# Performance work log

Measured on AMD Instinct MI355X. Metric: run time of the kernel, lower is better.

Reference implementation:

```python
"""Bidirectional hybrid encoder trunk: DEPTH post-norm (DeepNorm) layers.

Each layer: one combined input projection of the residual stream x (B,S,D) whose
columns are partitioned among three parallel head groups, which all read the same
(post-normalised) stream:
  A) differential softmax attention, 4 heads (rotary, theta=10000), width 512
  B) FNet Fourier mixing, 4 channel groups of 64: Re(2-D DFT over (positions,
     group channels)) followed by a per-group linear map, width 256
  C) bidirectional gated linear attention (GLA, chunked), 4 heads, width 256;
     one forward and one backward scan with separate low-rank decay gates, summed
Group outputs are concatenated (512+256+256 = D) into ONE output projection, then
x <- LayerNorm(alpha*x + mixer(x)); x <- LayerNorm(alpha*x + SwiGLU(x)).
Input x: (BATCH, SEQ, D_MODEL) float32. Output: (BATCH, SEQ, D_MODEL).
"""
import math
import jax, jax.numpy as jnp
from jax import lax
import numpy as np

D_MODEL = 1024
BATCH = 8
SEQ = 2048
DEPTH = 2

DIFF_HEADS = 4
DIFF_QK_DIM = D_MODEL // 16
DIFF_V_DIM = 2 * DIFF_QK_DIM
DIFF_WIDTH = DIFF_HEADS * DIFF_V_DIM
DIFF_QK_COLS = DIFF_HEADS * 2 * DIFF_QK_DIM
Q_BLOCK = 128
ROPE_THETA = 10000.0
FOURIER_GROUPS = 4
FOURIER_GROUP_DIM = D_MODEL // 16
FOURIER_WIDTH = FOURIER_GROUPS * FOURIER_GROUP_DIM
GLA_HEADS = 4
GLA_V_DIM = D_MODEL // 16
GLA_K_DIM = GLA_V_DIM // 2
GLA_WIDTH = GLA_HEADS * GLA_V_DIM
GLA_K_COLS = GLA_HEADS * GLA_K_DIM
GLA_GATE_RANK = 16
GLA_GATE_TAU = 16.0
GLA_CHUNK = 64
IN_WIDTH = 3 * DIFF_QK_COLS + FOURIER_WIDTH + 2 * GLA_K_COLS + 2 * GLA_WIDTH + 2 * GLA_GATE_RANK
MIX_WIDTH = DIFF_WIDTH + FOURIER_WIDTH + GLA_WIDTH
FFN_HIDDEN = ((math.ceil(8 * D_MODEL / 3) + 255) // 256) * 256
DEEPNORM_ALPHA = (2 * DEPTH) ** 0.25
DEEPNORM_BETA = (8 * DEPTH) ** -0.25
LN_EPS = 1e-5


def layer_norm(x, g, b):
    xf = x.astype(jnp.float32)
    mu = jnp.mean(xf, axis=-1, keepdims=True)
    var = jnp.mean(jnp.square(xf - mu), axis=-1, keepdims=True)
    y = (xf - mu) * lax.rsqrt(var + LN_EPS)
    return (y * g.astype(jnp.float32) + b.astype(jnp.float32)).astype(x.dtype)


def rms_norm(x, g):
    xf = x.astype(jnp.float32)
    y = xf * lax.rsqrt(jnp.mean(jnp.square(xf), axis=-1, keepdims=True) + LN_EPS)
    return (y * g.astype(jnp.float32)).astype(x.dtype)


def rope_tables(seq_len, dim):
    pos = jnp.arange(seq_len, dtype=jnp.float32)
    inv_freq = ROPE_THETA ** (-jnp.arange(0, dim, 2, dtype=jnp.float32) / dim)
    ang = pos[:, None] * inv_freq[None, :]
    return jnp.cos(ang), jnp.sin(ang)


def apply_rope(t, cos, sin):
    tf = t.astype(jnp.float32)
    half = tf.shape[-1] // 2
    t1, t2 = tf[..., :half], tf[..., half:]
    c = cos[None, :, None, None, :]
    s = sin[None, :, None, None, :]
    return jnp.concatenate([t1 * c - t2 * s, t2 * c + t1 * s], axis=-1).astype(t.dtype)


def split_in_proj(h):
    sizes = (DIFF_QK_COLS, DIFF_QK_COLS, DIFF_WIDTH, FOURIER_WIDTH,
             GLA_K_COLS, GLA_K_COLS, GLA_WIDTH, GLA_WIDTH, 2 * GLA_GATE_RANK)
    idx = np.cumsum(sizes)[:-1].tolist()
    return jnp.split(h, idx, axis=-1)


def diff_attention(q, k, v, lam_params, lam_init, g, cos, sin):
    B, S, _ = q.shape
    qh = apply_rope(q.reshape(B, S, DIFF_HEADS, 2, DIFF_QK_DIM), cos, sin)
    kh = apply_rope(k.reshape(B, S, DIFF_HEADS, 2, DIFF_QK_DIM), cos, sin)
    vh = v.reshape(B, S, DIFF_HEADS, DIFF_V_DIM)
    lp = lam_params.astype(jnp.float32)
    lam = jnp.exp(jnp.sum(lp[0] * lp[1])) - jnp.exp(jnp.sum(lp[2] * lp[3])) + lam_init
    scale = DIFF_QK_DIM ** -0.5
    nb = S // Q_BLOCK
    qb = jnp.moveaxis(qh.reshape(B, nb, Q_BLOCK, DIFF_HEADS, 2, DIFF_QK_DIM), 1, 0)

    def block(qi):
        s = jnp.einsum('bqhmd,bkhmd->bhmqk', qi, kh,
                       preferred_element_type=jnp.float32) * scale
        p = jax.nn.softmax(s, axis=-1)
        a = p[:, :, 0] - lam * p[:, :, 1]
        return jnp.einsum('bhqk,bkhe->bqhe', a.astype(vh.dtype), vh)

    o = lax.map(block, qb)
    o = jnp.moveaxis(o, 0, 1).reshape(B, S, DIFF_HEADS, DIFF_V_DIM)
    o = rms_norm(o, g) * (1.0 - lam_init)
    return o.reshape(B, S, DIFF_WIDTH)


def fourier_mix(u, w):
    B, S, _ = u.shape
    uf = u.astype(jnp.float32).reshape(B, S, FOURIER_GROUPS, FOURIER_GROUP_DIM)
    z = jnp.fft.fft2(uf, axes=(1, 3), norm='ortho').real
    y = jnp.einsum('bsgc,gce->bsge', z.astype(u.dtype), w)
    return y.reshape(B, S, FOURIER_WIDTH)


def gla_causal_chunked(q, k, v, g):
    B, H, S, dk = q.shape
    dv = v.shape[-1]
    C = GLA_CHUNK
    N = S // C
    q = q.reshape(B, H, N, C, dk)
    k = k.reshape(B, H, N, C, dk)
    v = v.reshape(B, H, N, C, dv)
    b = lax.cumsum(g.reshape(B, H, N, C, dk), axis=3)
    q_t = q * jnp.exp(b)
    k_t = k * jnp.exp(-b)
    mask = jnp.tril(jnp.ones((C, C), jnp.float32))
    a = jnp.einsum('bhncd,bhned->bhnce', q_t, k_t) * mask
    o_intra = jnp.einsum('bhnce,bhnev->bhncv', a, v)
    b_last = b[:, :, :, -1:, :]
    chunk_kv = jnp.einsum('bhncd,bhncv->bhndv', k * jnp.exp(b_last - b), v)
    chunk_decay = jnp.exp(b_last[:, :, :, 0, :])

    def step(state, inp):
        dec, kv = inp
        return dec[..., None] * state + kv, state

    init = jnp.zeros((B, H, dk, dv), jnp.float32)
    _, s_prev = lax.scan(step, init, (jnp.moveaxis(chunk_decay, 2, 0),
                                      jnp.moveaxis(chunk_kv, 2, 0)))
    s_prev = jnp.moveaxis(s_prev, 0, 2)
    o_inter = jnp.einsum('bhncd,bhndv->bhncv', q_t, s_prev)
    return (o_intra + o_inter).reshape(B, H, S, dv)


def gla_bidirectional(q, k, v, r, z, w2, b2, g):
    B, S, _ = q.shape

    def heads(t, d):
        return t.astype(jnp.float32).reshape(B, S, GLA_HEADS, d).transpose(0, 2, 1, 3)

    qh = heads(q, GLA_K_DIM) * GLA_K_DIM ** -0.5
    kh = heads(k, GLA_K_DIM)
    vh = heads(v, GLA_V_DIM)
    zz = z.astype(jnp.float32).reshape(B, S, 2, GLA_GATE_RANK)
    logit = jnp.einsum('bsdr,drk->dbsk', zz, w2.astype(jnp.float32)) \
        + b2.astype(jnp.float32)[:, None, None, :]
    log_a = jax.nn.log_sigmoid(logit) / GLA_GATE_TAU
    ga_f = heads(log_a[0], GLA_K_DIM)
    ga_b = heads(log_a[1], GLA_K_DIM)
    flip = lambda t: jnp.flip(t, axis=2)
    o_f = gla_causal_chunked(qh, kh, vh, ga_f)
    o_b = flip(gla_causal_chunked(flip(qh), flip(kh), flip(vh), flip(ga_b)))
    o = (o_f + o_b).transpose(0, 2, 1, 3)
    gate = jax.nn.silu(r.astype(jnp.float32)).reshape(B, S, GLA_HEADS, GLA_V_DIM)
    o = rms_norm(o, g) * gate
    return o.reshape(B, S, GLA_WIDTH).astype(q.dtype)


def hybrid_mixer(x, w_in, lam_params, lam_init, diff_g, fourier_w, gla_w2, gla_b2,
                 gla_g, w_out, cos, sin):
    h = jnp.einsum('bsd,de->bse', x, w_in)
    dq, dk, dv, fu, gq, gk, gv, gr, gz = split_in_proj(h)
    o_diff = diff_attention(dq, dk, dv, lam_params, lam_init, diff_g, cos, sin)
    o_four = fourier_mix(fu, fourier_w)
    o_gla = gla_bidirectional(gq, gk, gv, gr, gz, gla_w2, gla_b2, gla_g)
    o = jnp.concatenate([o_diff, o_four.astype(o_diff.dtype), o_gla.astype(o_diff.dtype)], axis=-1)
    return jnp.einsum('bse,ed->bsd', o, w_out)


def swiglu_ffn(x, w_gate, w_up, w_down):
    hg = jnp.einsum('bsd,df->bsf', x, w_gate)
    hu = jnp.einsum('bsd,df->bsf', x, w_up)
    return jnp.einsum('bsf,fd->bsd', jax.nn.silu(hg) * hu, w_down)


def setup_inputs(seed: int = 0) -> dict:
    key = jax.random.key(seed)
    ks = jax.random.split(key, 16)
    f32 = jnp.float32
    nrm = lambda k, shape: jax.random.normal(k, shape, f32)
    x = nrm(ks[0], (BATCH, SEQ, D_MODEL))
    col_scale = jnp.concatenate([
        jnp.ones((2 * DIFF_QK_COLS,), f32),
        jnp.full((DIFF_WIDTH,), DEEPNORM_BETA, f32),
        jnp.ones((FOURIER_WIDTH + 2 * GLA_K_COLS,), f32),
        jnp.full((GLA_WIDTH,), DEEPNORM_BETA, f32),
        jnp.ones((GLA_WIDTH + 2 * GLA_GATE_RANK,), f32)])
    w_in = nrm(ks[1], (DEPTH, D_MODEL, IN_WIDTH)) * (D_MODEL ** -0.5) * col_scale
    diff_lambda = nrm(ks[2], (DEPTH, 4, DIFF_QK_DIM)) * 0.1
    diff_norm_g = 1.0 + 0.02 * nrm(ks[3], (DEPTH, DIFF_V_DIM))
    fourier_w = nrm(ks[4], (DEPTH, FOURIER_GROUPS, FOURIER_GROUP_DIM, FOURIER_GROUP_DIM)) \
        * (FOURIER_GROUP_DIM ** -0.5)
    gla_gate_w2 = nrm(ks[5], (DEPTH, 2, GLA_GATE_RANK, GLA_K_COLS)) * (GLA_GATE_RANK ** -0.5)
    gla_gate_b2 = 0.1 * nrm(ks[6], (DEPTH, 2, GLA_K_COLS))
    gla_norm_g = 1.0 + 0.02 * nrm(ks[7], (DEPTH, GLA_V_DIM))
    w_out = nrm(ks[8], (DEPTH, MIX_WIDTH, D_MODEL)) * (MIX_WIDTH ** -0.5) * DEEPNORM_BETA
    ln1_g = 1.0 + 0.02 * nrm(ks[9], (DEPTH, D_MODEL))
    ln1_b = 0.02 * nrm(ks[10], (DEPTH, D_MODEL))
    ffn_w_gate = nrm(ks[11], (DEPTH, D_MODEL, FFN_HIDDEN)) * (D_MODEL ** -0.5)
    ffn_w_up = nrm(ks[12], (DEPTH, D_MODEL, FFN_HIDDEN)) * (D_MODEL ** -0.5)
    ffn_w_down = nrm(ks[13], (DEPTH, FFN_HIDDEN, D_MODEL)) * (FFN_HIDDEN ** -0.5) * DEEPNORM_BETA
    ln2_g = 1.0 + 0.02 * nrm(ks[14], (DEPTH, D_MODEL))
    ln2_b = 0.02 * nrm(ks[15], (DEPTH, D_MODEL))
    return {"x": x, "w_in": w_in, "diff_lambda": diff_lambda, "diff_norm_g": diff_norm_g,
            "fourier_w": fourier_w, "gla_gate_w2": gla_gate_w2, "gla_gate_b2": gla_gate_b2,
            "gla_norm_g": gla_norm_g, "w_out": w_out, "ln1_g": ln1_g, "ln1_b": ln1_b,
            "ffn_w_gate": ffn_w_gate, "ffn_w_up": ffn_w_up, "ffn_w_down": ffn_w_down,
            "ln2_g": ln2_g, "ln2_b": ln2_b}


def reference(x, w_in, diff_lambda, diff_norm_g, fourier_w, gla_gate_w2, gla_gate_b2,
              gla_norm_g, w_out, ln1_g, ln1_b, ffn_w_gate, ffn_w_up, ffn_w_down,
              ln2_g, ln2_b):
    cos, sin = rope_tables(x.shape[1], DIFF_QK_DIM)
    for l in range(DEPTH):
        lam_init = 0.8 - 0.6 * math.exp(-0.3 * l)
        m = hybrid_mixer(x, w_in[l], diff_lambda[l], lam_init, diff_norm_g[l], fourier_w[l],
                         gla_gate_w2[l], gla_gate_b2[l], gla_norm_g[l], w_out[l], cos, sin)
        x = layer_norm(DEEPNORM_ALPHA * x + m.astype(x.dtype), ln1_g[l], ln1_b[l])
        f = swiglu_ffn(x, ffn_w_gate[l], ffn_w_up[l], ffn_w_down[l])
        x = layer_norm(DEEPNORM_ALPHA * x + f.astype(x.dtype), ln2_g[l], ln2_b[l])
    return x
```

## Files before the change

### kernel.hip

```cpp
#include <hip/hip_runtime.h>
#include <cstdint>
#include <cstdio>
#include <cmath>

typedef unsigned short bf16_t;
namespace cfg {
constexpr int B = 8, S = 2048, D = 1024, T = B * S, L = 2;
constexpr int INW = 2592, NIN = 3072, FF = 2816, NGU = 2 * FF;
constexpr float ALPHA = 1.41421356237309515f;
constexpr float EPS = 1e-5f;
constexpr float QSCALE = 0.125f * 1.4426950408889634f;
constexpr float GQSCALE = 0.17677669529663687f;
constexpr size_t MiB = 1u << 20;
constexpr size_t WS_CTL = 0;
constexpr size_t WS_VEC = 1 * MiB;
constexpr size_t V_ROPEC = WS_VEC, V_ROPES = WS_VEC + 256 * 1024, V_MF = WS_VEC + 512 * 1024;
constexpr size_t V_C1IN = WS_VEC + 768 * 1024, V_C2IN = V_C1IN + 24 * 1024, V_C1GU = V_C2IN + 24 * 1024, V_C2GU = V_C1GU + 44 * 1024;
constexpr size_t WS_WIN = 2 * MiB, WS_WOUT = 14 * MiB, WS_WGU = 18 * MiB, WS_WDN = 40 * MiB, WS_TAB = 51 * MiB;
constexpr size_t SZ_WIN = 6 * MiB, SZ_WOUT = 2 * MiB, SZ_WGU = 11 * MiB, SZ_WDN = 5632 * 1024;
constexpr size_t WS_XB = 67 * MiB;
constexpr size_t WS_Y1 = 99 * MiB, WS_Q = 99 * MiB, WS_K = 115 * MiB, WS_V = 131 * MiB, WS_XT = 147 * MiB;
constexpr size_t WS_ACT = 163 * MiB, WS_GQK = 163 * MiB, WS_GV = 171 * MiB, WS_GR = 179 * MiB, WS_GL = 187 * MiB, WS_OC = 203 * MiB, WS_OF = 235 * MiB;
constexpr size_t WSB_GQK = WS_ACT, WSB_GV = WS_ACT + 1 * MiB, WSB_GR = WS_ACT + 2 * MiB, WSB_GL = WS_ACT + 3 * MiB, WSB_OC = WS_ACT + 5 * MiB, WSB_OF = WS_ACT + 9 * MiB;
constexpr size_t DLT_GQK = 10 * MiB, DLT_GV = 10 * MiB, DLT_GR = 10 * MiB, DLT_GL = 9 * MiB, DLT_OC = 7 * MiB, DLT_OF = 9 * MiB;
constexpr size_t WS_ST1 = 251 * MiB, WS_ST2 = 253 * MiB, WS_DEC = 255 * MiB, WS_END = 256 * MiB;
}
using namespace cfg;

__device__ __forceinline__ float bf2f(bf16_t v) { return __uint_as_float((unsigned)v << 16); }
__device__ __forceinline__ bf16_t f2bf(float f) { unsigned u = __float_as_uint(f); return (bf16_t)((u + 0x7fffu + ((u >> 16) & 1u)) >> 16); }


template <int M> __device__ __forceinline__ float xadd(float v) {
    if constexpr (M == 32) { auto r = __builtin_amdgcn_permlane32_swap(__float_as_uint(v), __float_as_uint(v), false, false); return __uint_as_float(r[0]) + __uint_as_float(r[1]); }
    else return v + __int_as_float(__builtin_amdgcn_ds_swizzle(__float_as_int(v), (M << 10) | 0x1f));
}
struct RowStat { float mu, rstd; };
__device__ __forceinline__ RowStat row_stat(const float* ST, int row) {
    float s = 0.f, ss = 0.f;
    for (int i = 0; i < 8; ++i) { const float4 a = *(const float4*)(ST + (size_t)row * 32 + 4 * i); s += a.x + a.z; ss += a.y + a.w; }
    const float mu = s * (1.f / 1024.f); const float var = ss * (1.f / 1024.f) - mu * mu;
    RowStat r; r.mu = mu; r.rstd = rsqrtf(fmaxf(var, 0.f) + EPS); return r;
}
namespace pg8 {
#define PG8_LAS __attribute__((address_space(3)))
typedef unsigned short bf16_t;
typedef short bf16x8 __attribute__((ext_vector_type(8)));
typedef float f32x4 __attribute__((ext_vector_type(4)));
typedef unsigned u32x4 __attribute__((ext_vector_type(4)));
constexpr int BM = 256, BK = 64, HALF = 128, HTB = HALF * BK * 2  , STAGE_BYTES = 8 * HTB, NXCD = 8, WGM = 8;

__host__ __device__ __forceinline__ int lds_byte(int r, int c) { const int st = (r >> 4) * 2 + (c >> 5), rr = r & 15, cc = c & 31, ob = rr * 64 + cc * 2; return st * 1024 + (ob ^ (((ob >> 9) & 1) << 5)); }
__host__ __device__ __forceinline__ void stage_rc(int b, int& R, int& C) { const int st = b / 1024, sb = b % 1024, swz = sb ^ (((sb >> 9) & 1) << 5); R = (st >> 1) * 16 + swz / 64; C = (st & 1) * 32 + (swz % 64) / 2; }
__host__ __device__ __forceinline__ int perm32(int rho) { const int n = rho >> 4, i = rho & 15; return 8 * (i >> 2) + 4 * n + (i & 3); }

struct Unit { int pm, pn; };
struct Gemm { const bf16_t* A; const bf16_t* Bt; int M, N, K; };

struct StaticOrder {
    int nM, nN, nwg, G, c;
    __host__ __device__ void init(int M, int N, int G_, int c_) { nM = M / BM; nN = N / BM; nwg = nM * nN; G = G_; c = c_; }
    __host__ __device__ bool next(int i, Unit& u) const {
        const long L = (long)i * G + c; if (L >= nwg) return false;
        int wgid = (int)L; { const int q = nwg / NXCD, r = nwg % NXCD, xcd = wgid % NXCD, off = wgid / NXCD; wgid = (xcd < r ? xcd * (q + 1) : r * (q + 1) + (xcd - r) * q) + off; }
        const int nig = WGM * nN, gid = wgid / nig, fm = gid * WGM, gsz = (nM - fm) < WGM ? (nM - fm) : WGM;
        u.pm = fm + ((wgid % nig) % gsz); u.pn = (wgid % nig) / gsz; return true;
    }
    __device__ __forceinline__ void a_ready(const Unit&) const {}
    __device__ __forceinline__ void done(const Unit&) const {}
};
template <class Epi, class Sched, bool ALIGN_EPI = false, bool SP2 = false>
__device__ __forceinline__ void gemm_phase(PG8_LAS unsigned char* lds, const Gemm g, const Sched& S, const Epi& E) {
    int tid_o = threadIdx.x; asm volatile("" : "+v"(tid_o));
    const int tid = tid_o, wid = __builtin_amdgcn_readfirstlane(tid >> 6), lane = tid & 63, wr = wid >> 2, wc = wid & 3, fr = lane & 15, fq = lane >> 4;
    const int K = g.K, nt = K / BK;
    unsigned voffA[2], voffB[2];
#pragma unroll
    for (int i = 0; i < 2; ++i) { int R, C; stage_rc(tid * 16 + i * 8192, R, C); const int Rb = Epi::PERM ? ((R & ~31) + perm32(R & 31)) : R;
        voffA[i] = (unsigned)(R * K + C) * 2u; voffB[i] = (unsigned)(Rb * K + C) * 2u; }
    const size_t kstep = (size_t)(BK * 2);
    const size_t hstep = (size_t)HALF * K * 2;
    const size_t tstep = 2 * hstep;
    const unsigned ldsw = (unsigned)wid * 1024u;
    const int aoff = lds_byte(wr * 64 + fr, fq * 8), boff = lds_byte(wc * 32 + fr, fq * 8);
#define PG8_SA(b, h) (((b) * 2 + (h)) * HTB)
#define PG8_SB(b, h) ((4 + (b) * 2 + (h)) * HTB)
#define PG8_STAGE(bufoff, gbase, voff) do { _Pragma("unroll") for (int _i = 0; _i < 2; ++_i) \
        __builtin_amdgcn_global_load_lds((const unsigned*)((const char*)(gbase) + (voff)[_i]), (PG8_LAS unsigned*)(lds + (bufoff) + ldsw + _i * 8192), 16, 0, 0); } while (0)
#define PG8_LDA(dst, b, h) do { _Pragma("unroll") for (int m = 0; m < 4; ++m) _Pragma("unroll") for (int k = 0; k < 2; ++k) dst[m][k] = *(const PG8_LAS bf16x8*)(lds + PG8_SA(b, h) + aoff + m * 2048 + k * 1024); } while (0)
#define PG8_LDB(dst, b, h) do { _Pragma("unroll") for (int n = 0; n < 2; ++n) _Pragma("unroll") for (int k = 0; k < 2; ++k) dst[n][k] = *(const PG8_LAS bf16x8*)(lds + PG8_SB(b, h) + boff + n * 2048 + k * 1024); } while (0)
#define PG8_MMA(ai, bj, At, Bt) do { __builtin_amdgcn_s_setprio(1); _Pragma("unroll") for (int m = 0; m < 4; ++m) _Pragma("unroll") for (int n = 0; n < 2; ++n) _Pragma("unroll") for (int k = 0; k < 2; ++k) \
        acc[ai][bj][m][n] = __builtin_amdgcn_mfma_f32_16x16x32_bf16(Bt[n][k], At[m][k], acc[ai][bj][m][n], 0, 0, 0); __builtin_amdgcn_s_setprio(0); } while (0)
#define PG8_WAIT_V(n) asm volatile("s_waitcnt vmcnt(" #n ")" ::: "memory")
#define PG8_WAIT_L(n) asm volatile("s_waitcnt lgkmcnt(" #n ")" ::: "memory")
#define PG8_BAR __builtin_amdgcn_s_barrier()
#define PG8_SCHED __builtin_amdgcn_sched_barrier(0)
    Unit cur, nxt; int ui = 0;
    if (!S.next(0, cur)) return;
    f32x4 acc[2][2][4][2];
#pragma unroll
    for (int a = 0; a < 2; ++a)
#pragma unroll
        for (int b = 0; b < 2; ++b)
#pragma unroll
            for (int m = 0; m < 4; ++m)
#pragma unroll
                for (int n = 0; n < 2; ++n) acc[a][b][m][n] = (f32x4){0.f, 0.f, 0.f, 0.f};
    bf16x8 At[4][2], B0[2][2], B1[2][2];
    const char* cA = (const char*)g.A + (size_t)cur.pm * tstep; const char* cB = (const char*)g.Bt + (size_t)cur.pn * tstep;
    S.a_ready(cur);
    if constexpr (SP2) {
        PG8_STAGE(PG8_SB(0, 0), cB, voffB); PG8_STAGE(PG8_SB(0, 1), cB + hstep, voffB); PG8_STAGE(PG8_SA(0, 0), cA, voffA); PG8_STAGE(PG8_SA(0, 1), cA + hstep, voffA);
        if (wr == 1) PG8_BAR;
        PG8_WAIT_V(2); PG8_BAR;
        PG8_STAGE(PG8_SB(1, 0), cB + kstep, voffB); PG8_STAGE(PG8_SA(1, 0), cA + kstep, voffA); PG8_STAGE(PG8_SB(1, 1), cB + hstep + kstep, voffB);
        PG8_WAIT_V(6); PG8_BAR;
    } else {
        PG8_STAGE(PG8_SB(0, 0), cB, voffB); PG8_STAGE(PG8_SA(0, 0), cA, voffA); PG8_STAGE(PG8_SB(0, 1), cB + hstep, voffB); PG8_STAGE(PG8_SA(0, 1), cA + hstep, voffA);
        if (wr == 1) PG8_BAR;
        PG8_WAIT_V(4); PG8_BAR;
        PG8_STAGE(PG8_SB(1, 0), cB + kstep, voffB); PG8_STAGE(PG8_SA(1, 0), cA + kstep, voffA); PG8_STAGE(PG8_SB(1, 1), cB + hstep + kstep, voffB);
        PG8_WAIT_V(6); PG8_BAR;
    }
    for (;;) {
        const bool has_next = S.next(ui + 1, nxt);
        const char* nA = has_next ? (const char*)g.A + (size_t)nxt.pm * tstep : cA; const char* nB = has_next ? (const char*)g.Bt + (size_t)nxt.pn * tstep : cB;
        for (int t = 0; t < nt; t += 2) {
            const bool last = (t == nt - 2);
            const char* a1 = cA + (size_t)(t + 1) * kstep;
            const char* a2 = last ? nA : cA + (size_t)(t + 2) * kstep; const char* b2 = last ? nB : cB + (size_t)(t + 2) * kstep;
            const char* a3 = a2 + kstep; const char* b3 = b2 + kstep;
            if (last && has_next) S.a_ready(nxt);
            if constexpr (SP2) {
            PG8_LDB(B0, 0, 0); PG8_LDB(B1, 0, 1); PG8_SCHED; PG8_LDA(At, 0, 0); PG8_STAGE(PG8_SA(1, 1), a1 + hstep, voffA);
            PG8_WAIT_V(8); PG8_WAIT_L(0); PG8_BAR; PG8_MMA(0, 0, At, B0); PG8_MMA(0, 1, At, B1); PG8_BAR; PG8_SCHED;
            PG8_LDA(At, 0, 1); PG8_STAGE(PG8_SB(0, 0), b2, voffB); PG8_STAGE(PG8_SB(0, 1), b2 + hstep, voffB); PG8_STAGE(PG8_SA(0, 0), a2, voffA);
            PG8_WAIT_V(8); PG8_WAIT_L(0); PG8_BAR; PG8_MMA(1, 0, At, B0); PG8_MMA(1, 1, At, B1); PG8_BAR; PG8_SCHED;
            PG8_LDB(B0, 1, 0); PG8_LDB(B1, 1, 1); PG8_SCHED; PG8_LDA(At, 1, 0); PG8_STAGE(PG8_SA(0, 1), a2 + hstep, voffA);
            PG8_WAIT_V(8); PG8_WAIT_L(0); PG8_BAR; PG8_MMA(0, 0, At, B0); PG8_MMA(0, 1, At, B1); PG8_BAR; PG8_SCHED;
            PG8_LDA(At, 1, 1); PG8_STAGE(PG8_SB(1, 0), b3, voffB); PG8_STAGE(PG8_SB(1, 1), b3 + hstep, voffB); PG8_STAGE(PG8_SA(1, 0), a3, voffA);
            PG8_WAIT_V(8); PG8_WAIT_L(0); PG8_BAR; PG8_MMA(1, 0, At, B0); PG8_MMA(1, 1, At, B1); PG8_BAR; PG8_SCHED;
            } else {
            PG8_LDB(B0, 0, 0); PG8_SCHED; PG8_LDA(At, 0, 0); PG8_STAGE(PG8_SA(1, 1), a1 + hstep, voffA);
            PG8_WAIT_L(8); PG8_BAR; PG8_WAIT_L(0); PG8_MMA(0, 0, At, B0); PG8_BAR; PG8_SCHED;
            PG8_LDB(B1, 0, 1); PG8_STAGE(PG8_SB(0, 0), b2, voffB);
            PG8_BAR; PG8_WAIT_L(0); PG8_MMA(0, 1, At, B1); PG8_BAR;
            PG8_LDA(At, 0, 1); PG8_STAGE(PG8_SA(0, 0), a2, voffA);
            PG8_BAR; PG8_WAIT_L(0); PG8_MMA(1, 0, At, B0); PG8_BAR; PG8_SCHED;
            PG8_STAGE(PG8_SB(0, 1), b2 + hstep, voffB);
            PG8_WAIT_V(6); PG8_BAR; PG8_MMA(1, 1, At, B1); PG8_BAR;
            PG8_LDB(B0, 1, 0); PG8_SCHED; PG8_LDA(At, 1, 0); PG8_STAGE(PG8_SA(0, 1), a2 + hstep, voffA);
            PG8_WAIT_L(8); PG8_BAR; PG8_WAIT_L(0); PG8_MMA(0, 0, At, B0); PG8_BAR; PG8_SCHED;
            PG8_LDB(B1, 1, 1); PG8_STAGE(PG8_SB(1, 0), b3, voffB);
            PG8_BAR; PG8_WAIT_L(0); PG8_MMA(0, 1, At, B1); PG8_BAR;
            PG8_LDA(At, 1, 1); PG8_STAGE(PG8_SA(1, 0), a3, voffA);
            PG8_BAR; PG8_WAIT_L(0); PG8_MMA(1, 0, At, B0); PG8_BAR; PG8_SCHED;
            PG8_STAGE(PG8_SB(1, 1), b3 + hstep, voffB);
            PG8_WAIT_V(6); PG8_BAR; PG8_MMA(1, 1, At, B1); PG8_BAR;
            }
        }
        if constexpr (ALIGN_EPI) { if (wr == 0) PG8_BAR; }
        if constexpr (!Epi::AFTER_DRAIN) { E(acc, cur, wr, wc, fr, fq); S.done(cur); }
        if (!has_next) break;
#pragma unroll
        for (int a = 0; a < 2; ++a)
#pragma unroll
            for (int b = 0; b < 2; ++b)
#pragma unroll
                for (int m = 0; m < 4; ++m)
#pragma unroll
                    for (int n = 0; n < 2; ++n) acc[a][b][m][n] = (f32x4){0.f, 0.f, 0.f, 0.f};
        cur = nxt; cA = nA; cB = nB; ++ui;
        if constexpr (ALIGN_EPI) { if (wr == 1) PG8_BAR; }
    }
    PG8_WAIT_V(0);
    if constexpr (!ALIGN_EPI) { if (wr == 0) PG8_BAR; }
    PG8_BAR;
    if constexpr (Epi::AFTER_DRAIN) { E.fused(acc, cur, wr, wc, fr, fq, lds, wid, lane); S.done(cur); }
#undef PG8_SA
#undef PG8_SB
#undef PG8_STAGE
#undef PG8_LDA
#undef PG8_LDB
#undef PG8_MMA
#undef PG8_WAIT_V
#undef PG8_WAIT_L
#undef PG8_BAR
#undef PG8_SCHED
}
}
namespace pg8 {
__device__ __forceinline__ unsigned cvt_pk_bf16(float lo, float hi) { unsigned r; asm volatile("v_cvt_pk_bf16_f32 %0, %1, %2" : "=v"(r) : "v"(lo), "v"(hi)); return r; }
__device__ __forceinline__ void st8(bf16_t* p, const f32x4 a, const f32x4 b) { u32x4 w; w.x = cvt_pk_bf16(a[0], a[1]); w.y = cvt_pk_bf16(a[2], a[3]); w.z = cvt_pk_bf16(b[0], b[1]); w.w = cvt_pk_bf16(b[2], b[3]); *(u32x4*)p = w; }
__device__ __forceinline__ void st8nt(bf16_t* p, const f32x4 a, const f32x4 b) { u32x4 w; w.x = cvt_pk_bf16(a[0], a[1]); w.y = cvt_pk_bf16(a[2], a[3]); w.z = cvt_pk_bf16(b[0], b[1]); w.w = cvt_pk_bf16(b[2], b[3]); __builtin_nontemporal_store(w, (u32x4*)p); }
struct RS { float a, b; };
struct StatLd { f32x4 x, y; };
__device__ __forceinline__ StatLd stat_load(const float* ST, int row, int fq) { const f32x4* p = (const f32x4*)(ST + (size_t)row * 32 + fq * 8); StatLd r; r.x = p[0]; r.y = p[1]; return r; }
__device__ __forceinline__ RS stat_fin(const StatLd& t) {
    float s = (t.x[0] + t.x[2]) + (t.y[0] + t.y[2]), ss = (t.x[1] + t.x[3]) + (t.y[1] + t.y[3]);
    s = xadd<16>(s); ss = xadd<16>(ss); s = xadd<32>(s); ss = xadd<32>(ss);
    const float mu = s * (1.f / 1024.f), var = ss * (1.f / 1024.f) - mu * mu, rstd = rsqrtf(fmaxf(var, 0.f) + cfg::EPS);
    RS r; r.a = rstd; r.b = -rstd * mu; return r;
}
__device__ __forceinline__ RS row_stat16(const float* ST, int row, int fq) { return stat_fin(stat_load(ST, row, fq)); }
__device__ __forceinline__ float fsilu(float x) { return x * __builtin_amdgcn_rcpf(1.f + __expf(-x)); }
__device__ __forceinline__ float flogsig16(float x) { return (fminf(x, 0.f) - __logf(1.f + __expf(-fabsf(x)))) * (1.f / 16.f); }

struct FEpiIn {
    static constexpr bool PERM = true, AFTER_DRAIN = false;
    unsigned char* ws; const float* b2; int l; const PG8_LAS float* rsl;
    struct RowLd { f32x4 rc[2], rsn[2]; };
    template <int KIND> __device__ __forceinline__ RowLd load_row(int row, const float (&invf)[8]) const {
        RowLd r;
        if constexpr (KIND == 0) { const float pos = (float)(row & 2047);
#pragma unroll
            for (int e = 0; e < 8; ++e) { const float ang = pos * invf[e]; double rv = (double)ang * 0.15915494309189535; rv -= floor(rv); const float rev = (float)rv;
                r.rc[e >> 2][e & 3] = __builtin_amdgcn_cosf(rev); r.rsn[e >> 2][e & 3] = __builtin_amdgcn_sinf(rev); } }
        return r;
    }
    template <int KIND> __device__ __forceinline__ void rows(const f32x4 (&acc)[2][2][4][2], const Unit& u, int wr, int wc, int fr, int fq) const {
        const int pn = u.pn, cw = 32 * wc + 8 * fq, row0 = u.pm * BM + 64 * wr + fr;
        const bool st = l != 0;
        f32x4 k1[2][2], k2[2][2], bias[2][2];
        const float qs = __uint_as_float(__builtin_amdgcn_readfirstlane(__float_as_uint(pn < 2 ? cfg::QSCALE : 1.f)));
        float invf[8];
        if constexpr (KIND == 0) {
#pragma unroll
            for (int e = 0; e < 8; ++e) invf[e] = exp2f(-(float)(8 * fq + e) * (13.287712379549449f / 32.f)); }
        RowLd cur = load_row<KIND>(row0, invf), nxt;
        if (st) {
#pragma unroll
            for (int bj = 0; bj < 2; ++bj)
#pragma unroll
                for (int n = 0; n < 2; ++n) {
                    if constexpr (KIND == 2) {
                        const float* fp = (const float*)(ws + cfg::V_MF) + (size_t)(l * 8) * 512 + (pn - 6) * 256 + cw + 128 * bj + 4 * n;
                        k1[bj][n] = (*(const f32x4*)fp + *(const f32x4*)(fp + 1024)) + (*(const f32x4*)(fp + 2048) + *(const f32x4*)(fp + 3072));
                        k2[bj][n] = (*(const f32x4*)(fp + 512) + *(const f32x4*)(fp + 1536)) + (*(const f32x4*)(fp + 2560) + *(const f32x4*)(fp + 3584));
                    } else { const float* c1 = (const float*)(ws + cfg::V_C1IN) + l * cfg::NIN + pn * 256 + cw; const float* c2 = (const float*)(ws + cfg::V_C2IN) + l * cfg::NIN + pn * 256 + cw;
                        k1[bj][n] = *(const f32x4*)(c1 + 128 * bj + 4 * n); k2[bj][n] = *(const f32x4*)(c2 + 128 * bj + 4 * n); } } }
        if constexpr (KIND == 6) {
#pragma unroll
            for (int bj = 0; bj < 2; ++bj)
#pragma unroll
                for (int n = 0; n < 2; ++n) bias[bj][n] = *(const f32x4*)(b2 + 128 * bj + cw + 4 * n); }
#pragma unroll
        for (int i = 0; i < 8; ++i) {
            const int ai = i >> 2, m = i & 3, row = row0 + 128 * ai + 16 * m, pos = row & 2047;
            if (i < 7) nxt = load_row<KIND>(row0 + 128 * ((i + 1) >> 2) + 16 * ((i + 1) & 3), invf);
            f32x4 v[2][2];
            if (st) { typedef float f32x2 __attribute__((ext_vector_type(2))); const f32x2 t2 = *(const PG8_LAS f32x2*)(rsl + 2 * (128 * ai + 64 * wr + 16 * m + fr)); RS rs; rs.a = t2[0]; rs.b = t2[1];
#pragma unroll
                for (int bj = 0; bj < 2; ++bj)
#pragma unroll
                    for (int n = 0; n < 2; ++n) v[bj][n] = rs.a * acc[ai][bj][m][n] + (rs.b * k1[bj][n] + k2[bj][n]);
            } else {
#pragma unroll
                for (int bj = 0; bj < 2; ++bj)
#pragma unroll
                    for (int n = 0; n < 2; ++n) v[bj][n] = acc[ai][bj][m][n]; }
            if constexpr (KIND == 0) {
                f32x4 a0 = v[0][0] * cur.rc[0] - v[1][0] * cur.rsn[0], a1 = v[0][1] * cur.rc[1] - v[1][1] * cur.rsn[1];
                f32x4 b0 = v[1][0] * cur.rc[0] + v[0][0] * cur.rsn[0], b1 = v[1][1] * cur.rc[1] + v[0][1] * cur.rsn[1];
                a0 = a0 * qs; a1 = a1 * qs; b0 = b0 * qs; b1 = b1 * qs;
                bf16_t* dst = (bf16_t*)(ws + (pn < 2 ? cfg::WS_Q : cfg::WS_K)) + (size_t)row * 512 + (4 * (pn & 1) + wc) * 64 + 8 * fq;
                st8(dst, a0, a1); st8(dst + 32, b0, b1);
            } else if constexpr (KIND == 1) {
                bf16_t* dst = (bf16_t*)(ws + cfg::WS_V) + (size_t)row * 512 + (pn - 4) * 256 + cw; st8(dst, v[0][0], v[0][1]); st8(dst + 128, v[1][0], v[1][1]);
            } else if constexpr (KIND == 2) {
                bf16_t* dst = (bf16_t*)(ws + cfg::WS_TAB) + (size_t)row * 512 + (pn - 6) * 256 + cw; st8(dst, v[0][0], v[0][1]); st8(dst + 128, v[1][0], v[1][1]);
            } else if constexpr (KIND == 3) {
                bf16_t* dst = (bf16_t*)(ws + cfg::WSB_GQK + (size_t)(u.pm >> 3) * cfg::DLT_GQK) + (size_t)row * 256 + cw; st8(dst, v[0][0] * cfg::GQSCALE, v[0][1] * cfg::GQSCALE); st8(dst + 128, v[1][0], v[1][1]);
            } else if constexpr (KIND == 4) {
                bf16_t* dst = (bf16_t*)(ws + cfg::WSB_GV + (size_t)(u.pm >> 3) * cfg::DLT_GV) + (size_t)row * 256 + cw; st8(dst, v[0][0], v[0][1]); st8(dst + 128, v[1][0], v[1][1]);
            } else if constexpr (KIND == 5) {
                bf16_t* dst = (bf16_t*)(ws + cfg::WSB_GR + (size_t)(u.pm >> 3) * cfg::DLT_GR) + (size_t)row * 256 + cw;
#pragma unroll
                for (int bj = 0; bj < 2; ++bj) { f32x4 x0 = v[bj][0], x1 = v[bj][1];
#pragma unroll
                    for (int e = 0; e < 4; ++e) { x0[e] = fsilu(x0[e]); x1[e] = fsilu(x1[e]); } st8(dst + 128 * bj, x0, x1); }
            } else {
                float* dst = (float*)(ws + cfg::WSB_GL + (size_t)(u.pm >> 3) * cfg::DLT_GL) + (size_t)row * 256 + cw;
#pragma unroll
                for (int bj = 0; bj < 2; ++bj)
#pragma unroll
                    for (int n = 0; n < 2; ++n) { f32x4 x = v[bj][n] + bias[bj][n];
#pragma unroll
                        for (int e = 0; e < 4; ++e) x[e] = flogsig16(x[e]); *(f32x4*)(dst + 128 * bj + 4 * n) = x; }
            }
            if (i < 7) cur = nxt;
        }
    }
    __device__ __forceinline__ void operator()(const f32x4 (&acc)[2][2][4][2], const Unit& u, int wr, int wc, int fr, int fq) const {
        asm volatile("" : "+v"(fr), "+v"(fq));
        unsigned zo = 0u; asm volatile("" : "+s"(zo)); FEpiIn me = *this; me.ws = ws + zo;
        const int pn = u.pn;
        if (pn < 4) me.rows<0>(acc, u, wr, wc, fr, fq); else if (pn < 6) me.rows<1>(acc, u, wr, wc, fr, fq); else if (pn < 8) me.rows<2>(acc, u, wr, wc, fr, fq);
        else if (pn == 8) me.rows<3>(acc, u, wr, wc, fr, fq); else if (pn == 9) me.rows<4>(acc, u, wr, wc, fr, fq); else if (pn == 10) me.rows<5>(acc, u, wr, wc, fr, fq); else me.rows<6>(acc, u, wr, wc, fr, fq);
    }
};
struct FEpiRes {
    static constexpr bool PERM = true, AFTER_DRAIN = false;
    const PG8_LAS float* stprev;
    const float* g; const float* bb; bf16_t* XB; float* ST;
    struct RowLd { u32x4 xb[2]; };
    __device__ __forceinline__ RowLd load_row(int row, int col0, int fq) const {
        RowLd r; const size_t off = (size_t)row * 1024 + col0;
        r.xb[0] = *(const u32x4*)(XB + off); r.xb[1] = *(const u32x4*)(XB + off + 128);
        return r;
    }
    __device__ __forceinline__ void operator()(const f32x4 (&acc)[2][2][4][2], const Unit& u, int wr, int wc, int fr, int fq) const {
        asm volatile("" : "+v"(fr), "+v"(fq));
        const int col0 = u.pn * BM + 32 * wc + 8 * fq, row0 = u.pm * BM + 64 * wr + fr;
        f32x4 gv[2][2], bv[2][2];
        RowLd cur = load_row(row0, col0, fq), nxt;
        if (stprev) {
#pragma unroll
            for (int bj = 0; bj < 2; ++bj)
#pragma unroll
                for (int n = 0; n < 2; ++n) { gv[bj][n] = *(const f32x4*)(g + col0 + 128 * bj + 4 * n); bv[bj][n] = *(const f32x4*)(bb + col0 + 128 * bj + 4 * n); } }
#pragma unroll
        for (int i = 0; i < 8; ++i) { const int ai = i >> 2, m = i & 3, row = row0 + 128 * ai + 16 * m; const size_t off = (size_t)row * 1024 + col0;
            if (i < 7) nxt = load_row(row0 + 128 * ((i + 1) >> 2) + 16 * ((i + 1) & 3), col0, fq);
            RS rs; rs.a = 1.f; rs.b = 0.f; if (stprev) { typedef float f32x2 __attribute__((ext_vector_type(2))); const f32x2 t2 = *(const PG8_LAS f32x2*)(stprev + 2 * (128 * ai + 64 * wr + 16 * m + fr)); rs.a = t2[0]; rs.b = t2[1]; }
            float s = 0.f, ss = 0.f;
#pragma unroll
            for (int bj = 0; bj < 2; ++bj) { f32x4 y[2];
#pragma unroll
                for (int n = 0; n < 2; ++n) { const unsigned w0 = cur.xb[bj][2 * n], w1 = cur.xb[bj][2 * n + 1];
                    f32x4 x = (f32x4){__uint_as_float(w0 << 16), __uint_as_float(w0 & 0xffff0000u), __uint_as_float(w1 << 16), __uint_as_float(w1 & 0xffff0000u)};
                    if (stprev) x = (rs.a * x + rs.b) * gv[bj][n] + bv[bj][n];
                    y[n] = cfg::ALPHA * x + acc[ai][bj][m][n];
                    s += (y[n][0] + y[n][1]) + (y[n][2] + y[n][3]); ss += (y[n][0] * y[n][0] + y[n][1] * y[n][1]) + (y[n][2] * y[n][2] + y[n][3] * y[n][3]); }
                st8nt(XB + off + 128 * bj, y[0], y[1]); }
            s = xadd<16>(s); ss = xadd<16>(ss); s = xadd<32>(s); ss = xadd<32>(ss);
            if (fq == 0) { typedef float f32x2 __attribute__((ext_vector_type(2))); *(f32x2*)(ST + (size_t)row * 32 + (u.pn * 4 + wc) * 2) = (f32x2){s, ss}; }
            if (i < 7) cur = nxt; }
    }
};
struct FEpiGU {
    static constexpr bool PERM = true, AFTER_DRAIN = false;
    const PG8_LAS float* rsl;
    const float* c1; const float* c2; bf16_t* ACT;
    __device__ __forceinline__ void operator()(const f32x4 (&acc)[2][2][4][2], const Unit& u, int wr, int wc, int fr, int fq) const {
        asm volatile("" : "+v"(fr), "+v"(fq));
        const int cw = 32 * wc + 8 * fq, row0 = u.pm * BM + 64 * wr + fr; const float* c1p = c1 + u.pn * 256 + cw; const float* c2p = c2 + u.pn * 256 + cw;
        typedef float f32x2 __attribute__((ext_vector_type(2)));
        f32x4 k1[2][2], k2[2][2];
#pragma unroll
        for (int bj = 0; bj < 2; ++bj)
#pragma unroll
            for (int n = 0; n < 2; ++n) { k1[bj][n] = *(const f32x4*)(c1p + 128 * bj + 4 * n); k2[bj][n] = *(const f32x4*)(c2p + 128 * bj + 4 * n); }
#pragma unroll
        for (int i = 0; i < 8; ++i) { const int ai = i >> 2, m = i & 3; const f32x2 rs = *(const PG8_LAS f32x2*)(rsl + 2 * (128 * ai + 64 * wr + 16 * m + fr)); f32x4 a[2];
#pragma unroll
            for (int n = 0; n < 2; ++n) { const f32x4 hg = rs[0] * acc[ai][0][m][n] + (rs[1] * k1[0][n] + k2[0][n]), hu = rs[0] * acc[ai][1][m][n] + (rs[1] * k1[1][n] + k2[1][n]);
#pragma unroll
                for (int e = 0; e < 4; ++e) a[n][e] = fsilu(hg[e]) * hu[e]; }
            st8nt(ACT + (size_t)(row0 + 128 * ai + 16 * m) * cfg::FF + 128 * u.pn + cw, a[0], a[1]); }
    }
};
struct FEpiFour {
    static constexpr bool PERM = true, AFTER_DRAIN = false;
    bf16_t* OC;
    __device__ __forceinline__ void operator()(const f32x4 (&acc)[2][2][4][2], const Unit& u, int wr, int wc, int fr, int fq) const {
        asm volatile("" : "+v"(fr), "+v"(fq));
        const int cw = 32 * wc + 8 * fq;
#pragma unroll
        for (int ai = 0; ai < 2; ++ai)
#pragma unroll
            for (int m = 0; m < 4; ++m) { const int row = u.pm * BM + 128 * ai + 64 * wr + 16 * m + fr; bf16_t* dst = OC + (size_t)(u.pn * 2048 + row) * 1024 + 512 + cw;
                st8(dst, acc[ai][0][m][0], acc[ai][0][m][1]); st8(dst + 128, acc[ai][1][m][0], acc[ai][1][m][1]); }
    }
};
}
namespace att {
using bf16x8 = __attribute__((ext_vector_type(8))) short;
using s16x4  = __attribute__((ext_vector_type(4))) short;
using f32x16 = __attribute__((ext_vector_type(16))) float;
using u32x4  = __attribute__((ext_vector_type(4))) unsigned;
constexpr int NW = 8, QBLK = 32, KVBLK = 64, LD = 512, NT = cfg::S / KVBLK;
constexpr int SHM_V = KVBLK * 128 * 2, SHM_K = KVBLK * 128 * 2, SHM_X = 2 * SHM_V + 2 * SHM_K, SHM_ATTN = SHM_X + NW * 64 * 4;
constexpr float THRL = 6.0f;
#define ATT_KSWZ(row, colB) ((row) * 256 + ((colB) ^ (((row) & 7) << 4)))
#define ATT_SBAR() __builtin_amdgcn_sched_barrier(0)
__device__ __forceinline__ int crow(int r, int hi) { return (r & 3) + 8 * (r >> 2) + 4 * hi; }
__device__ __forceinline__ unsigned cvtpk(float lo, float hi) { unsigned r; asm volatile("v_cvt_pk_bf16_f32 %0, %1, %2" : "=v"(r) : "v"(lo), "v"(hi)); return r; }
__device__ __forceinline__ void softmaxP(f32x16& p0, f32x16& p1, float& m_reg, float& l_reg, f32x16& negm, float& alpha, bool first, bf16x8& pa0, bf16x8& pa1, bf16x8& pa2, bf16x8& pa3) {
#define ATT_M3(a, b, c) fmaxf(fmaxf(a, b), c)
  const float t0 = ATT_M3(p0[0], p0[1], p0[2]), t1 = ATT_M3(p0[3], p0[4], p0[5]), t2 = ATT_M3(p0[6], p0[7], p0[8]), t3 = ATT_M3(p0[9], p0[10], p0[11]), t4 = ATT_M3(p0[12], p0[13], p0[14]);
  const float t5 = ATT_M3(p0[15], p1[0], p1[1]), t6 = ATT_M3(p1[2], p1[3], p1[4]), t7 = ATT_M3(p1[5], p1[6], p1[7]), t8 = ATT_M3(p1[8], p1[9], p1[10]), t9 = ATT_M3(p1[11], p1[12], p1[13]);
  const float u0 = ATT_M3(t0, t1, t2), u1 = ATT_M3(t3, t4, t5), u2 = ATT_M3(t6, t7, t8), u3 = ATT_M3(t9, p1[14], p1[15]);
  float pmax = fmaxf(fmaxf(u0, u1), fmaxf(u2, u3));
#undef ATT_M3
  { auto rr = __builtin_amdgcn_permlane32_swap(__float_as_uint(pmax), __float_as_uint(pmax), false, false); pmax = fmaxf(__uint_as_float(rr[0]), __uint_as_float(rr[1])); }
  const float thr = first ? -3.0e38f : THRL;
  if (__builtin_expect(__all(pmax <= thr), 1)) { alpha = 1.f; }
  else { const float dl = first ? pmax : fmaxf(pmax, 0.f); alpha = first ? 0.f : __builtin_amdgcn_exp2f(-dl); m_reg += dl;
#pragma unroll
    for (int r = 0; r < 16; ++r) { p0[r] -= dl; p1[r] -= dl; negm[r] -= dl; } }
#pragma unroll
  for (int r = 0; r < 16; ++r) p0[r] = __builtin_amdgcn_exp2f(p0[r]);
#pragma unroll
  for (int r = 0; r < 16; ++r) p1[r] = __builtin_amdgcn_exp2f(p1[r]);
  { float q0 = p0[0] + p1[0], q1 = p0[1] + p1[1], q2 = p0[2] + p1[2], q3 = p0[3] + p1[3];
#pragma unroll
    for (int r = 4; r < 16; r += 4) { q0 += p0[r] + p1[r]; q1 += p0[r + 1] + p1[r + 1]; q2 += p0[r + 2] + p1[r + 2]; q3 += p0[r + 3] + p1[r + 3]; }
    float ps = (q0 + q1) + (q2 + q3);
    auto rr = __builtin_amdgcn_permlane32_swap(__float_as_uint(ps), __float_as_uint(ps), false, false); ps = __uint_as_float(rr[0]) + __uint_as_float(rr[1]);
    l_reg = l_reg * alpha + ps; }
#define ATT_PK4(P, BASE, OUT) do { u32x4 w = {cvtpk(P[BASE + 0], P[BASE + 1]), cvtpk(P[BASE + 2], P[BASE + 3]), cvtpk(P[BASE + 4], P[BASE + 5]), cvtpk(P[BASE + 6], P[BASE + 7])}; \
    OUT = *reinterpret_cast<bf16x8*>(&w); } while (0)
  ATT_PK4(p0, 0, pa0); ATT_PK4(p0, 8, pa1); ATT_PK4(p1, 0, pa2); ATT_PK4(p1, 8, pa3);
#undef ATT_PK4
}
template <int OFF> __device__ __forceinline__ bf16x8 k_read(int ka) { bf16x8 r; asm volatile("ds_read_b128 %0, %1 offset:%2" : "=&v"(r) : "v"(ka), "i"(OFF) : "memory"); return r; }
template <int KB> __device__ __forceinline__ void k_load2(bf16x8* kf, int ka0, int ka1) {
  kf[0] = k_read<KB * SHM_K>(ka0); kf[1] = k_read<KB * SHM_K + 8192>(ka0); kf[2] = k_read<KB * SHM_K>(ka1); kf[3] = k_read<KB * SHM_K + 8192>(ka1);
}
__device__ __forceinline__ void qk_mma2(f32x16& p0, f32x16& p1, const bf16x8* kf, bf16x8 q0, bf16x8 q1) {
  p0 = __builtin_amdgcn_mfma_f32_32x32x16_bf16(kf[0], q0, p0, 0, 0, 0); p1 = __builtin_amdgcn_mfma_f32_32x32x16_bf16(kf[1], q0, p1, 0, 0, 0);
  p0 = __builtin_amdgcn_mfma_f32_32x32x16_bf16(kf[2], q1, p0, 0, 0, 0); p1 = __builtin_amdgcn_mfma_f32_32x32x16_bf16(kf[3], q1, p1, 0, 0, 0);
}
__device__ __forceinline__ int v_st(int k, int c) { return ((k >> 3) * 4 + (c >> 5)) * 512 + ((k & 7) * 32 + (c & 31)) * 2; }
__device__ __forceinline__ int v_rd_base(int lane) { return ((lane & 3) << 3) | (((lane >> 2) & 3) << 6) | (((lane >> 4) & 1) << 5) | (((lane >> 5) & 1) << 8); }
constexpr int v_rd_off(int d0, int ks, int half) { return d0 * 512 + ks * 4096 + half * 2048; }
template <int OFF> __device__ __forceinline__ s16x4 tr_read(int vb) { s16x4 r; asm volatile("ds_read_b64_tr_b16 %0, %1 offset:%2" : "=&v"(r) : "v"(vb), "i"(OFF) : "memory"); return r; }
struct VF { s16x4 l[4], h[4]; };
template <int KS> __device__ __forceinline__ void vf_load(VF& f, int vb) {
  f.l[0] = tr_read<v_rd_off(0, KS, 0)>(vb); f.h[0] = tr_read<v_rd_off(0, KS, 1)>(vb); f.l[1] = tr_read<v_rd_off(1, KS, 0)>(vb); f.h[1] = tr_read<v_rd_off(1, KS, 1)>(vb);
  f.l[2] = tr_read<v_rd_off(2, KS, 0)>(vb); f.h[2] = tr_read<v_rd_off(2, KS, 1)>(vb); f.l[3] = tr_read<v_rd_off(3, KS, 0)>(vb); f.h[3] = tr_read<v_rd_off(3, KS, 1)>(vb);
}
__device__ __forceinline__ void pv_step(f32x16* o, bf16x8 pa, const VF& f) {
#define ATT_PK(L, H) (bf16x8){L[0], L[1], L[2], L[3], H[0], H[1], H[2], H[3]}
  o[0] = __builtin_amdgcn_mfma_f32_32x32x16_bf16(pa, ATT_PK(f.l[0], f.h[0]), o[0], 0, 0, 0);
  o[1] = __builtin_amdgcn_mfma_f32_32x32x16_bf16(pa, ATT_PK(f.l[1], f.h[1]), o[1], 0, 0, 0);
  o[2] = __builtin_amdgcn_mfma_f32_32x32x16_bf16(pa, ATT_PK(f.l[2], f.h[2]), o[2], 0, 0, 0);
  o[3] = __builtin_amdgcn_mfma_f32_32x32x16_bf16(pa, ATT_PK(f.l[3], f.h[3]), o[3], 0, 0, 0);
#undef ATT_PK
}
#define ATT_LWAIT(n) do { asm volatile("s_waitcnt lgkmcnt(" #n ")" ::: "memory"); ATT_SBAR(); } while (0)
template <int MP> __device__ __forceinline__ void att_give(const f32x16* o, float* Xw, int r32, int hi) {
  constexpr int RG = MP ? 0 : 8;
#pragma unroll
  for (int rr = 0; rr < 8; ++rr)
#pragma unroll
    for (int d0 = 0; d0 < 4; ++d0) Xw[(crow(RG + rr, hi) & 15) * 128 + d0 * 32 + r32] = o[d0][RG + rr];
}
template <int MP> __device__ __forceinline__ void att_fin(const f32x16* o, const float* Xr, float lam, const float (&gq)[4], bf16_t* OCw, int r32, int hi, int lane) {
  constexpr int RK = MP ? 8 : 0;
  unsigned pk[8][4];
#pragma unroll
  for (int rr = 0; rr < 8; ++rr) { const int lr = crow(RK + rr, hi) & 15;
    float df[4], ssq = 0.f;
#pragma unroll
    for (int d0 = 0; d0 < 4; ++d0) { const float x = Xr[lr * 128 + d0 * 32 + r32]; df[d0] = MP ? x - lam * o[d0][RK + rr] : o[d0][RK + rr] - lam * x; ssq += df[d0] * df[d0]; }
    ssq = xadd<1>(ssq); ssq = xadd<2>(ssq); ssq = xadd<4>(ssq); ssq = xadd<8>(ssq); ssq = xadd<16>(ssq);
    const float rn = rsqrtf(ssq * (1.f / 128.f) + cfg::EPS);
#pragma unroll
    for (int d0 = 0; d0 < 4; ++d0) pk[rr][d0] = cvtpk(df[d0] * rn * gq[d0], 0.f); }
  char* stg = (char*)Xr;
#pragma unroll
  for (int rr = 0; rr < 8; ++rr) { const int lr = crow(RK + rr, hi) & 15;
#pragma unroll
    for (int d0 = 0; d0 < 4; ++d0) *(unsigned short*)(stg + lr * 272 + (d0 * 32 + r32) * 2) = (unsigned short)pk[rr][d0]; }
#pragma unroll
  for (int i = 0; i < 4; ++i) { const int c = lane + 64 * i, row = c >> 4, cc = c & 15;
    const u32x4 v = *(const u32x4*)(stg + row * 272 + cc * 16); *(u32x4*)(OCw + (size_t)row * 1024 + cc * 8) = v; }
}
__device__ __forceinline__ void attn_unit(int b, int h, int qb, const bf16_t* __restrict__ Qg, const bf16_t* __restrict__ Kg, const bf16_t* __restrict__ Vg, bf16_t* __restrict__ OC,
                                          const float* __restrict__ lamp, const float* __restrict__ dgv, int layer, char* lds) {
  int tid_o = threadIdx.x; asm volatile("" : "+v"(tid_o));
  const int tid = tid_o, wid = __builtin_amdgcn_readfirstlane(tid >> 6), lane = tid & 63, r32 = lane & 31, hi = lane >> 5, mp = wid >> 2, wl = wid & 3, mofs = mp * 64;
  char* V_lds = lds; char* K_lds = lds + 2 * SHM_V;
  float* ws = (float*)(lds + SHM_X) + wid * 64; float* al_l = ws + 32;
  float m_reg = 0.f, l_reg = 0.f; f32x16 o[4] = {}, negm = {}; bf16x8 qr[4];
  const int q0 = qb * 128 + wl * QBLK;
  const bf16_t* Qw = Qg + (size_t)(b * cfg::S + q0 + r32) * LD + h * 128 + mofs + hi * 8;
#pragma unroll
  for (int d0 = 0; d0 < 4; ++d0) qr[d0] = *reinterpret_cast<const bf16x8*>(Qw + d0 * 16);
  const bf16_t* Kh = Kg + (size_t)b * cfg::S * LD + h * 128; const bf16_t* Vh = Vg + (size_t)b * cfg::S * LD + h * 128;
  const int vb0 = (int)(uintptr_t)V_lds + v_rd_base(lane);
  const int ka0 = (int)(uintptr_t)K_lds + ATT_KSWZ(r32, (mofs + hi * 8) * 2);
  const int gt = tid & 255, gr = gt >> 4, gc = (gt & 15) * 8;
  const bf16_t* gsrc = (mp ? Kh : Vh) + (size_t)gr * LD + gc;
  char* gdst = mp ? K_lds + ATT_KSWZ(gr, gc * 2) : V_lds + v_st(gr, gc);
  const int tofs = mp ? 2 : 0;
  bf16x8 st_[2][4];
#define ATT_GLOAD(i, t) do { const int t_ = (t) < NT ? (t) : NT - 1;     \
    _Pragma("unroll") for (int q_ = 0; q_ < 4; ++q_) st_[i][q_] = *reinterpret_cast<const bf16x8*>(gsrc + (size_t)(t_ * 64 + 16 * q_) * LD); } while (0)
#define ATT_GWRITE(i, t) do { asm volatile("s_waitcnt vmcnt(4)" ::: "memory"); if ((t) < NT) { \
    _Pragma("unroll") for (int q_ = 0; q_ < 4; ++q_) *(bf16x8*)(gdst + (i) * 16384 + q_ * 4096) = st_[i][q_]; } } while (0)
#define ATT_RESC(a) do { if (__any((a) < 1.f)) { if (hi == 0) al_l[r32] = (a); asm volatile("s_waitcnt lgkmcnt(0)" ::: "memory"); \
    _Pragma("unroll") for (int r = 0; r < 16; ++r) { const float a_ = al_l[crow(r, hi)]; _Pragma("unroll") for (int d = 0; d < 4; ++d) o[d][r] *= a_; } } } while (0)
  f32x16 s0, s1; float al; bf16x8 pa0, pa1, pa2, pa3, kf[8]; VF f0, f1;
#define ATT_VSEG(I, p) do { ATT_GWRITE(I, (p) + tofs); ATT_GLOAD(I, (p) + tofs + 2); ATT_SBAR(); \
    softmaxP(s0, s1, m_reg, l_reg, negm, al, (p) == 0, pa0, pa1, pa2, pa3); ATT_RESC(al); } while (0)
#define ATT_OL(pa) do { } while (0)
#define ATT_QK(KB) do { k_load2<KB>(kf, ka0, ka0 ^ 32); k_load2<KB>(kf + 4, ka0 ^ 64, ka0 ^ 96); ATT_LWAIT(4); s0 = negm; s1 = negm; qk_mma2(s0, s1, kf, qr[0], qr[1]); ATT_LWAIT(0); qk_mma2(s0, s1, kf + 4, qr[2], qr[3]); ATT_SBAR(); } while (0)
#define ATT_MSEG(VB, KB, QK) do { vf_load<0>(f0, vb0 + (VB) * SHM_V); vf_load<1>(f1, vb0 + (VB) * SHM_V); ATT_SBAR(); \
    ATT_LWAIT(8); pv_step(o, pa0, f0); ATT_OL(pa0); vf_load<2>(f0, vb0 + (VB) * SHM_V); \
    ATT_LWAIT(8); pv_step(o, pa1, f1); ATT_OL(pa1); vf_load<3>(f1, vb0 + (VB) * SHM_V); \
    if constexpr (QK) { k_load2<KB>(kf, ka0, ka0 ^ 32); ATT_LWAIT(12); } else ATT_LWAIT(8); \
    pv_step(o, pa2, f0); ATT_OL(pa2); \
    if constexpr (QK) ATT_LWAIT(4); else ATT_LWAIT(0); \
    pv_step(o, pa3, f1); ATT_OL(pa3); \
    if constexpr (QK) { k_load2<KB>(kf + 4, ka0 ^ 64, ka0 ^ 96); ATT_LWAIT(4); s0 = negm; s1 = negm; qk_mma2(s0, s1, kf, qr[0], qr[1]); ATT_LWAIT(0); qk_mma2(s0, s1, kf + 4, qr[2], qr[3]); } ATT_SBAR(); } while (0)
  { const int kr = tid >> 4, kc = (tid & 15) * 8;
    const bf16x8 k0 = *reinterpret_cast<const bf16x8*>(&Kh[(size_t)kr * LD + kc]), k1 = *reinterpret_cast<const bf16x8*>(&Kh[(size_t)(32 + kr) * LD + kc]);
    const bf16x8 k2 = *reinterpret_cast<const bf16x8*>(&Kh[(size_t)(64 + kr) * LD + kc]), k3 = *reinterpret_cast<const bf16x8*>(&Kh[(size_t)(96 + kr) * LD + kc]);
    ATT_GLOAD(0, tofs); ATT_GLOAD(1, tofs + 1);
    asm volatile("s_waitcnt vmcnt(8)" ::: "memory");
    *(bf16x8*)(K_lds + ATT_KSWZ(kr, kc * 2)) = k0; *(bf16x8*)(K_lds + ATT_KSWZ(32 + kr, kc * 2)) = k1;
    *(bf16x8*)(K_lds + SHM_K + ATT_KSWZ(kr, kc * 2)) = k2; *(bf16x8*)(K_lds + SHM_K + ATT_KSWZ(32 + kr, kc * 2)) = k3; }
  __syncthreads();
  if (mp) __syncthreads();
  ATT_QK(0); __syncthreads();
  for (int p = 0; p + 2 < NT; p += 2) {
    ATT_VSEG(0, p);           __syncthreads();
    ATT_MSEG(0, 1, true);     __syncthreads();
    ATT_VSEG(1, p + 1);       __syncthreads();
    ATT_MSEG(1, 0, true);     __syncthreads();
  }
  ATT_VSEG(0, NT - 2);   __syncthreads();
  ATT_MSEG(0, 1, true);   __syncthreads();
  ATT_VSEG(1, NT - 1);   __syncthreads();
  ATT_MSEG(1, 0, false);  __syncthreads();
  if (!mp) __syncthreads();
  const float lp0 = lamp[lane], lp1 = lamp[64 + lane], lp2 = lamp[128 + lane], lp3 = lamp[192 + lane];
  float gq[4];
#pragma unroll
  for (int d0 = 0; d0 < 4; ++d0) gq[d0] = dgv[d0 * 32 + r32];
  float* li_l = ws; if (hi == 0) li_l[r32] = l_reg; asm volatile("s_waitcnt lgkmcnt(0)" ::: "memory");
#pragma unroll
  for (int r = 0; r < 16; ++r) { const float rl = __builtin_amdgcn_rcpf(li_l[crow(r, hi)]);
#pragma unroll
    for (int d0 = 0; d0 < 4; ++d0) o[d0][r] *= rl; }
  __syncthreads();
  float* X = (float*)lds;
  const float* Xr = X + wid * 2048; float* Xw = X + (wid ^ 4) * 2048;
  int layer_o = __builtin_amdgcn_readfirstlane(layer); asm volatile("" : "+s"(layer_o)); const float lam_init = layer_o == 0 ? 0.2f : 0.35550906759f;
  if (mp == 0) att_give<0>(o, Xw, r32, hi); else att_give<1>(o, Xw, r32, hi);
  float lam; { float s1 = lp0 * lp1, s2 = lp2 * lp3;
    s1 = xadd<1>(s1); s2 = xadd<1>(s2); s1 = xadd<2>(s1); s2 = xadd<2>(s2); s1 = xadd<4>(s1); s2 = xadd<4>(s2); s1 = xadd<8>(s1); s2 = xadd<8>(s2); s1 = xadd<16>(s1); s2 = xadd<16>(s2); s1 = xadd<32>(s1); s2 = xadd<32>(s2);
    lam = __expf(s1) - __expf(s2) + lam_init; }
#pragma unroll
  for (int d0 = 0; d0 < 4; ++d0) gq[d0] *= (1.f - lam_init);
  __syncthreads();
  bf16_t* OCw = OC + (size_t)(b * cfg::S + q0 + 16 * mp) * 1024 + h * 128;
  if (mp == 0) att_fin<0>(o, Xr, lam, gq, OCw, r32, hi, lane); else att_fin<1>(o, Xr, lam, gq, OCw, r32, hi, lane);
  __syncthreads();
#undef ATT_GLOAD
#undef ATT_GWRITE
#undef ATT_VSEG
#undef ATT_MSEG
#undef ATT_RESC
#undef ATT_OL
#undef ATT_QK
}
#undef ATT_KSWZ
#undef ATT_SBAR
}
namespace gla {
using att::bf16x8; using att::s16x4; using att::f32x16; using att::u32x4; using att::crow; using att::cvtpk; using att::tr_read;
typedef float f32x4 __attribute__((ext_vector_type(4)));
typedef unsigned u32x2 __attribute__((ext_vector_type(2)));
#define GLAS __attribute__((address_space(3)))
constexpr int KT_STRIDE = 144;
constexpr int A_KT = 0, A_V = 36864, A_BEND = A_V + 32768;
constexpr int B_QT = 0, B_KT = 32768, B_V = 65536, B_SC = 98304;
__device__ __forceinline__ int v_st64(int k, int c) { const int kk = (k & ~0xC) | ((k & 4) << 1) | ((k & 8) >> 1); return ((kk >> 3) * 2 + (c >> 5)) * 512 + ((kk & 7) * 32 + (c & 31)) * 2; }
constexpr int v_off64(int d0, int ks, int half) { return d0 * 512 + ks * 2048 + half * 1024; }
__device__ __forceinline__ float bf2f_(unsigned short v) { return __uint_as_float((unsigned)v << 16); }
__device__ __forceinline__ void load_v_tile(const bf16_t* __restrict__ src, GLAS unsigned char* dst, int lane) {
    u32x4 tv[8];
#pragma unroll
    for (int i = 0; i < 8; ++i) { const int row = (lane >> 3) + 8 * i, ch = lane & 7; tv[i] = *(const u32x4*)(src + (size_t)row * 256 + ch * 8); }
#pragma unroll
    for (int i = 0; i < 8; ++i) { const int row = (lane >> 3) + 8 * i, ch = lane & 7; *(GLAS u32x4*)(dst + v_st64(row, ch * 8)) = tv[i]; }
}
#define GLA_PK(L, H) (bf16x8){L[0], L[1], L[2], L[3], H[0], H[1], H[2], H[3]}
#define GLA_MM4(o0, o1, vb, AF) do { \
    const s16x4 l00 = tr_read<v_off64(0, 0, 0)>(vb), h00 = tr_read<v_off64(0, 0, 1)>(vb), l01 = tr_read<v_off64(0, 1, 0)>(vb), h01 = tr_read<v_off64(0, 1, 1)>(vb); \
    const s16x4 l02 = tr_read<v_off64(0, 2, 0)>(vb), h02 = tr_read<v_off64(0, 2, 1)>(vb), l03 = tr_read<v_off64(0, 3, 0)>(vb), h03 = tr_read<v_off64(0, 3, 1)>(vb); \
    const s16x4 l10 = tr_read<v_off64(1, 0, 0)>(vb), h10 = tr_read<v_off64(1, 0, 1)>(vb), l11 = tr_read<v_off64(1, 1, 0)>(vb), h11 = tr_read<v_off64(1, 1, 1)>(vb); \
    const s16x4 l12 = tr_read<v_off64(1, 2, 0)>(vb), h12 = tr_read<v_off64(1, 2, 1)>(vb), l13 = tr_read<v_off64(1, 3, 0)>(vb), h13 = tr_read<v_off64(1, 3, 1)>(vb); \
    asm volatile("s_waitcnt lgkmcnt(0)" ::: "memory"); __builtin_amdgcn_sched_barrier(0); \
    o0 = __builtin_amdgcn_mfma_f32_32x32x16_bf16(AF(0), GLA_PK(l00, h00), o0, 0, 0, 0); o1 = __builtin_amdgcn_mfma_f32_32x32x16_bf16(AF(0), GLA_PK(l10, h10), o1, 0, 0, 0); \
    o0 = __builtin_amdgcn_mfma_f32_32x32x16_bf16(AF(1), GLA_PK(l01, h01), o0, 0, 0, 0); o1 = __builtin_amdgcn_mfma_f32_32x32x16_bf16(AF(1), GLA_PK(l11, h11), o1, 0, 0, 0); \
    o0 = __builtin_amdgcn_mfma_f32_32x32x16_bf16(AF(2), GLA_PK(l02, h02), o0, 0, 0, 0); o1 = __builtin_amdgcn_mfma_f32_32x32x16_bf16(AF(2), GLA_PK(l12, h12), o1, 0, 0, 0); \
    o0 = __builtin_amdgcn_mfma_f32_32x32x16_bf16(AF(3), GLA_PK(l03, h03), o0, 0, 0, 0); o1 = __builtin_amdgcn_mfma_f32_32x32x16_bf16(AF(3), GLA_PK(l13, h13), o1, 0, 0, 0); } while (0)
__device__ __forceinline__ bf16x8 afrag_tr(const GLAS unsigned char* row, int ks, int hi) { return *(const GLAS bf16x8*)(row + (16 * ks + 8 * hi) * 2); }

__device__ __forceinline__ void gla_a_item(int b, int h, int g, unsigned char* ws, GLAS unsigned char* lds) {
    int tid_o = threadIdx.x; asm volatile("" : "+v"(tid_o));
    const int tid = tid_o, wave = __builtin_amdgcn_readfirstlane(tid >> 6), lane = tid & 63, r32 = lane & 31, hi = lane >> 5;
    const float* GL = (const float*)(ws + cfg::WSB_GL + (size_t)b * cfg::DLT_GL); const bf16_t* GQK = (const bf16_t*)(ws + cfg::WSB_GQK + (size_t)b * cfg::DLT_GQK); const bf16_t* GV = (const bf16_t*)(ws + cfg::WSB_GV + (size_t)b * cfg::DLT_GV);
    float* KVC = (float*)(ws + cfg::WSB_OF + (size_t)b * cfg::DLT_OF); float* DEC = (float*)(ws + cfg::WS_DEC);
    const size_t tok0 = (size_t)b * 2048 + g * 256;
    GLAS float* bend_s = (GLAS float*)(lds + A_BEND);
    if (wave < 4) {
        const int c = wave, dir = lane >> 5, d = lane & 31;
        const float* gl = GL + (tok0 + c * 64) * 256 + dir * 128 + h * 32 + d; const bf16_t* kp = GQK + (tok0 + c * 64) * 256 + 128 + h * 32 + d;
        GLAS unsigned char* row = lds + A_KT + ((c * 2 + dir) * 32 + d) * KT_STRIDE; float bsum = 0.f; float gA[8], gB[8]; unsigned short kA[8], kB[8];
#define GLA_LOAD(G, K, blk) do { const int t0_ = dir ? 56 - 8 * (blk) : 8 * (blk); _Pragma("unroll") for (int i = 0; i < 8; ++i) { G[i] = gl[(size_t)(t0_ + i) * 256]; K[i] = kp[(size_t)(t0_ + i) * 256]; } } while (0)
#define GLA_PROC(G, K, blk) do { const int t0_ = dir ? 56 - 8 * (blk) : 8 * (blk); float kt[8]; \
            if (dir == 0) { _Pragma("unroll") for (int i = 0; i < 8; ++i) { bsum += G[i]; kt[i] = bf2f_(K[i]) * __expf(-bsum); } } \
            else { _Pragma("unroll") for (int i = 7; i >= 0; --i) { bsum += G[i]; kt[i] = bf2f_(K[i]) * __expf(-bsum); } } \
            u32x4 w; w.x = cvtpk(kt[0], kt[1]); w.y = cvtpk(kt[2], kt[3]); w.z = cvtpk(kt[4], kt[5]); w.w = cvtpk(kt[6], kt[7]); *(GLAS u32x4*)(row + t0_ * 2) = w; } while (0)
        GLA_LOAD(gA, kA, 0);
#pragma unroll
        for (int bp = 0; bp < 4; ++bp) { GLA_LOAD(gB, kB, 2 * bp + 1); GLA_PROC(gA, kA, 2 * bp); if (bp < 3) GLA_LOAD(gA, kA, 2 * bp + 2); GLA_PROC(gB, kB, 2 * bp + 1); }
#undef GLA_LOAD
#undef GLA_PROC
        bend_s[(c * 2 + dir) * 32 + d] = bsum;
        DEC[((size_t)((b * 4 + h) * 32 + g * 4 + c) * 2 + dir) * 32 + d] = __expf(bsum);
    } else { const int c = wave - 4; load_v_tile(GV + (tok0 + c * 64) * 256 + h * 64, lds + A_V + c * 8192, lane); }
    __syncthreads();
    {
        const int c = wave >> 1, dir = wave & 1; f32x16 o0 = {}, o1 = {};
        const int vb = (int)(unsigned)(uintptr_t)(lds + A_V + c * 8192) + att::v_rd_base(lane);
        const GLAS unsigned char* arow = lds + A_KT + ((c * 2 + dir) * 32 + r32) * KT_STRIDE;
#define GLA_AF(ks) afrag_tr(arow, ks, hi)
        GLA_MM4(o0, o1, vb, GLA_AF);
#undef GLA_AF
        float* dst = KVC + ((size_t)((b * 4 + h) * 32 + g * 4 + c) * 2 + dir) * 2048 + r32;
#pragma unroll
        for (int r = 0; r < 16; ++r) { const int d = crow(r, hi); const float sc = __expf(bend_s[(c * 2 + dir) * 32 + d]); dst[d * 64] = o0[r] * sc; dst[d * 64 + 32] = o1[r] * sc; }
    }
    __syncthreads();
}

__device__ __forceinline__ void gla_b_item(int b, int h, int g, unsigned char* ws, const float* __restrict__ gng, bf16_t* __restrict__ OC, GLAS unsigned char* lds) {
    int tid_o = threadIdx.x; asm volatile("" : "+v"(tid_o));
    const int tid = tid_o, wave = __builtin_amdgcn_readfirstlane(tid >> 6), lane = tid & 63, r32 = lane & 31, hi = lane >> 5;
    const float* GL = (const float*)(ws + cfg::WSB_GL + (size_t)b * cfg::DLT_GL); const bf16_t* GQK = (const bf16_t*)(ws + cfg::WSB_GQK + (size_t)b * cfg::DLT_GQK); const bf16_t* GV = (const bf16_t*)(ws + cfg::WSB_GV + (size_t)b * cfg::DLT_GV); const bf16_t* GR = (const bf16_t*)(ws + cfg::WSB_GR + (size_t)b * cfg::DLT_GR);
    const float* KVC = (const float*)(ws + cfg::WSB_OF + (size_t)b * cfg::DLT_OF) + (size_t)((b * 4 + h) * 32) * 2 * 2048; const float* DEC = (const float*)(ws + cfg::WS_DEC) + (size_t)((b * 4 + h) * 32) * 2 * 32;
    const size_t tok0 = (size_t)b * 2048 + g * 256;
    if (wave < 4) {
        const int c = wave, dir = lane >> 5, d = lane & 31;
        const float* gl = GL + (tok0 + c * 64) * 256 + dir * 128 + h * 32 + d; const bf16_t* qp = GQK + (tok0 + c * 64) * 256 + h * 32 + d;
        GLAS unsigned short* qt = (GLAS unsigned short*)(lds + B_QT + c * 8192) + dir * 32 + d;
        GLAS unsigned short* kt = (GLAS unsigned short*)(lds + B_KT + c * 8192 + dir * 4096) + d;
        float bsum = 0.f; float gA[8], gB[8]; unsigned short qA[8], kA[8], qB[8], kB[8];
#define GLB_LOAD(G, Q, K, blk) do { const int t0_ = dir ? 56 - 8 * (blk) : 8 * (blk); _Pragma("unroll") for (int i = 0; i < 8; ++i) { G[i] = gl[(size_t)(t0_ + i) * 256]; Q[i] = qp[(size_t)(t0_ + i) * 256]; K[i] = qp[(size_t)(t0_ + i) * 256 + 128]; } } while (0)
#define GLB_PROC(G, Q, K, blk) do { const int t0_ = dir ? 56 - 8 * (blk) : 8 * (blk); _Pragma("unroll") for (int ii = 0; ii < 8; ++ii) { \
            const float gi = dir ? G[7 - ii] : G[ii], qi = bf2f_(dir ? Q[7 - ii] : Q[ii]), ki = bf2f_(dir ? K[7 - ii] : K[ii]); const int tt = t0_ + (dir ? 7 - ii : ii); \
            bsum += gi; const float e = __expf(bsum), ei = __expf(-bsum); \
            qt[tt * 64] = (unsigned short)(cvtpk(qi * e, 0.f) & 0xffffu); kt[tt * 32] = (unsigned short)(cvtpk(ki * ei, 0.f) & 0xffffu); } } while (0)
        GLB_LOAD(gA, qA, kA, 0);
#pragma unroll
        for (int bp = 0; bp < 4; ++bp) { GLB_LOAD(gB, qB, kB, 2 * bp + 1); GLB_PROC(gA, qA, kA, 2 * bp); if (bp < 3) GLB_LOAD(gA, qA, kA, 2 * bp + 2); GLB_PROC(gB, qB, kB, 2 * bp + 1); }
#undef GLB_LOAD
#undef GLB_PROC
    } else {
        const int c = wave - 4;
        const int t2 = tid - 256, d = t2 >> 3, v8 = (t2 & 7) * 8;
        const float* kvp = KVC + d * 64 + v8; const float* dcp = DEC + d;
        const int F = 4 * g + 3;
        u32x4 tv[8];
#pragma unroll
        for (int i = 0; i < 8; ++i) { const int row = (lane >> 3) + 8 * i, ch = lane & 7; tv[i] = *(const u32x4*)(GV + (tok0 + c * 64) * 256 + h * 64 + (size_t)row * 256 + ch * 8); }
        f32x4 Sf0 = {0.f, 0.f, 0.f, 0.f}, Sf1 = Sf0, Sb0 = Sf0, Sb1 = Sf0;
        f32x4 a0A[8], a1A[8], a0B[8], a1B[8]; float dA[8], dB[8];
#define GLS_IDX(s_) (((s_) < F) ? (s_) * 2 : (31 - ((s_) - F)) * 2 + 1)
#define GLS_ISSUE(A0, A1, DD, s0) do { _Pragma("unroll") for (int j = 0; j < 8; ++j) { const int sc_ = (s0) + j < 34 ? (s0) + j : 33; const int ix_ = GLS_IDX(sc_); \
            A0[j] = *(const f32x4*)(kvp + (size_t)ix_ * 2048); A1[j] = *(const f32x4*)(kvp + (size_t)ix_ * 2048 + 4); DD[j] = dcp[ix_ * 32]; } } while (0)
#define GLS_WRITE(S0, S1, c4_, dofs_) do { u32x4 w; w.x = cvtpk(S0[0], S0[1]); w.y = cvtpk(S0[2], S0[3]); w.z = cvtpk(S1[0], S1[1]); w.w = cvtpk(S1[2], S1[3]); \
            *(GLAS u32x4*)(lds + B_SC + (c4_) * 8192 + v_st64((dofs_) + d, v8)) = w; } while (0)
#define GLS_PROC(A0, A1, DD, s0) do { _Pragma("unroll") for (int j = 0; j < 8; ++j) { const int s_ = (s0) + j; if (s_ < 34) { \
            if (s_ < F) { const int n_ = s_; if (n_ >= 4 * g) GLS_WRITE(Sf0, Sf1, n_ - 4 * g, 0); Sf0 = DD[j] * Sf0 + A0[j]; Sf1 = DD[j] * Sf1 + A1[j]; } \
            else { const int n_ = 31 - (s_ - F); if (n_ <= 4 * g + 3) GLS_WRITE(Sb0, Sb1, n_ - 4 * g, 32); Sb0 = DD[j] * Sb0 + A0[j]; Sb1 = DD[j] * Sb1 + A1[j]; } } } } while (0)
        GLS_ISSUE(a0A, a1A, dA, 0); GLS_ISSUE(a0B, a1B, dB, 8);
#pragma unroll
        for (int i = 0; i < 8; ++i) { const int row = (lane >> 3) + 8 * i, ch = lane & 7; *(GLAS u32x4*)(lds + B_V + c * 8192 + v_st64(row, ch * 8)) = tv[i]; }
        GLS_PROC(a0A, a1A, dA, 0);  GLS_ISSUE(a0A, a1A, dA, 16);
        GLS_PROC(a0B, a1B, dB, 8);  GLS_ISSUE(a0B, a1B, dB, 24);
        GLS_PROC(a0A, a1A, dA, 16); GLS_ISSUE(a0A, a1A, dA, 32);
        GLS_PROC(a0B, a1B, dB, 24);
        GLS_PROC(a0A, a1A, dA, 32);
        GLS_WRITE(Sf0, Sf1, 3, 0); GLS_WRITE(Sb0, Sb1, 0, 32);
#undef GLS_IDX
#undef GLS_ISSUE
#undef GLS_WRITE
#undef GLS_PROC
    }
    __syncthreads();
    {
        const int c = wave >> 1, th = wave & 1, t = 32 * th + r32;
        const GLAS unsigned char* qrow = lds + B_QT + c * 8192 + t * 128;
        f32x16 pf0 = {}, pf1 = {}, pb0 = {}, pb1 = {};
#pragma unroll
        for (int ks = 0; ks < 2; ++ks) {
            const bf16x8 qf = *(const GLAS bf16x8*)(qrow + (16 * ks + 8 * hi) * 2), qb = *(const GLAS bf16x8*)(qrow + (32 + 16 * ks + 8 * hi) * 2);
            const GLAS unsigned char* kf = lds + B_KT + c * 8192 + r32 * 64 + (16 * ks + 8 * hi) * 2; const GLAS unsigned char* kb = kf + 4096;
            pf0 = __builtin_amdgcn_mfma_f32_32x32x16_bf16(*(const GLAS bf16x8*)kf, qf, pf0, 0, 0, 0); pf1 = __builtin_amdgcn_mfma_f32_32x32x16_bf16(*(const GLAS bf16x8*)(kf + 2048), qf, pf1, 0, 0, 0);
            pb0 = __builtin_amdgcn_mfma_f32_32x32x16_bf16(*(const GLAS bf16x8*)kb, qb, pb0, 0, 0, 0); pb1 = __builtin_amdgcn_mfma_f32_32x32x16_bf16(*(const GLAS bf16x8*)(kb + 2048), qb, pb1, 0, 0, 0);
        }
#pragma unroll
        for (int r = 0; r < 16; ++r) { const int j0 = crow(r, hi), j1 = 32 + j0;
            pf0[r] = (j0 <= t ? pf0[r] : 0.f) + (j0 >= t ? pb0[r] : 0.f); pf1[r] = (j1 <= t ? pf1[r] : 0.f) + (j1 >= t ? pb1[r] : 0.f); }
        bf16x8 pa0, pa1, pa2, pa3;
#define GLA_PK4(P, BASE, OUT) do { unsigned a0 = cvtpk(P[BASE + 0], P[BASE + 1]), a1 = cvtpk(P[BASE + 2], P[BASE + 3]); unsigned b0 = cvtpk(P[BASE + 4], P[BASE + 5]), b1 = cvtpk(P[BASE + 6], P[BASE + 7]); \
    auto r0 = __builtin_amdgcn_permlane32_swap(a0, b0, false, false); auto r1 = __builtin_amdgcn_permlane32_swap(a1, b1, false, false); \
    u32x4 w = {r0[0], r1[0], r0[1], r1[1]}; OUT = *reinterpret_cast<bf16x8*>(&w); } while (0)
        GLA_PK4(pf0, 0, pa0); GLA_PK4(pf0, 8, pa1); GLA_PK4(pf1, 0, pa2); GLA_PK4(pf1, 8, pa3);
#undef GLA_PK4
        f32x16 o0 = {}, o1 = {};
        { const int vb = (int)(unsigned)(uintptr_t)(lds + B_V + c * 8192) + att::v_rd_base(lane);
#define GLA_AF(ks) ((ks) == 0 ? pa0 : (ks) == 1 ? pa1 : (ks) == 2 ? pa2 : pa3)
          GLA_MM4(o0, o1, vb, GLA_AF);
#undef GLA_AF
        }
        { const int vb = (int)(unsigned)(uintptr_t)(lds + B_SC + c * 8192) + att::v_rd_base(lane);
#define GLA_AF(ks) afrag_tr(qrow, ks, hi)
          GLA_MM4(o0, o1, vb, GLA_AF);
#undef GLA_AF
        }
        const float g0 = gng[r32], g1 = gng[32 + r32];
        const bf16_t* grb = GR + (tok0 + c * 64 + 32 * th) * 256 + h * 64 + r32; unsigned short gq0[16], gq1[16];
#pragma unroll
        for (int r = 0; r < 16; ++r) { gq0[r] = grb[(size_t)crow(r, hi) * 256]; gq1[r] = grb[(size_t)crow(r, hi) * 256 + 32]; }
#pragma unroll
        for (int r = 0; r < 16; ++r) {
            float ssq = o0[r] * o0[r] + o1[r] * o1[r];
            ssq = xadd<1>(ssq); ssq = xadd<2>(ssq); ssq = xadd<4>(ssq); ssq = xadd<8>(ssq); ssq = xadd<16>(ssq);
            const float rn = rsqrtf(ssq * (1.f / 64.f) + cfg::EPS);
            const size_t tok = tok0 + c * 64 + 32 * th + crow(r, hi);
            bf16_t* dst = OC + tok * 1024 + 768 + h * 64 + r32;
            dst[0] = (bf16_t)(cvtpk(o0[r] * rn * g0 * bf2f_(gq0[r]), 0.f) & 0xffffu); dst[32] = (bf16_t)(cvtpk(o1[r] * rn * g1 * bf2f_(gq1[r]), 0.f) & 0xffffu);
        }
    }
    __syncthreads();
}
#undef GLA_MM4
#undef GLA_PK
#undef GLAS
}
namespace fft {
using att::bf16x8; using att::s16x4; using att::f32x16; using att::u32x4; using att::crow; using att::cvtpk; using att::tr_read;
#define FLAS __attribute__((address_space(3)))
__device__ __forceinline__ int img_off(int k, int c) { const int kk = (k & ~0xC) | ((k & 4) << 1) | ((k & 8) >> 1); return ((kk >> 3) * 8 + (c >> 5)) * 512 + ((kk & 7) * 32 + (c & 31)) * 2; }
constexpr int rd_off(int ks, int half) { return ks * 8192 + half * 4096; }
#define FFT_PK(L, H) (bf16x8){L[0], L[1], L[2], L[3], H[0], H[1], H[2], H[3]}
typedef float f32x2_t __attribute__((ext_vector_type(2))); typedef __bf16 bf16x2_t __attribute__((ext_vector_type(2)));
__device__ __forceinline__ unsigned pk2f(float a, float b) { f32x2_t v = {a, b}; bf16x2_t r = __builtin_convertvector(v, bf16x2_t); return __builtin_bit_cast(unsigned, r); }

__device__ __forceinline__ void stage1_load(u32x4 (&tv)[4], int b, int s2, const bf16_t* __restrict__ FX) {
    int tid = threadIdx.x; asm volatile("" : "+v"(tid));
#pragma unroll
    for (int i = 0; i < 4; ++i) { const int p = tid + 512 * i, k = p >> 5, c8 = (p & 31) * 8; tv[i] = *(const u32x4*)(FX + (size_t)(b * 2048 + 64 * (k & 31) + s2) * 512 + (k >> 5) * 256 + c8); }
}
__device__ __forceinline__ void stage1_item(int b, int s2, const u32x4 (&tv)[4], bf16_t* __restrict__ I1, FLAS unsigned char* lds) {
    int tid_o = threadIdx.x; asm volatile("" : "+v"(tid_o));
    const int tid = tid_o, wave = __builtin_amdgcn_readfirstlane(tid >> 6), lane = tid & 63, r32 = lane & 31, hi = lane >> 5;
    bf16x8 F1[2][4];
#pragma unroll
    for (int ks = 0; ks < 4; ++ks) { float cr[8], ci[8];
#pragma unroll
        for (int j = 0; j < 8; ++j) { const int k = 16 * ks + 8 * hi + j, s1 = k & 31; const float rev = (float)((r32 * s1) & 31) * (1.f / 32.f); const float c = __builtin_amdgcn_cosf(rev), sn = __builtin_amdgcn_sinf(rev);
            const bool p1 = (k >> 5) != 0; cr[j] = p1 ? -sn : c; ci[j] = p1 ? -c : -sn; }
        u32x4 wr = {pk2f(cr[0], cr[1]), pk2f(cr[2], cr[3]), pk2f(cr[4], cr[5]), pk2f(cr[6], cr[7])}, wi = {pk2f(ci[0], ci[1]), pk2f(ci[2], ci[3]), pk2f(ci[4], ci[5]), pk2f(ci[6], ci[7])};
        F1[0][ks] = *reinterpret_cast<bf16x8*>(&wr); F1[1][ks] = *reinterpret_cast<bf16x8*>(&wi); }
    {
#pragma unroll
      for (int i = 0; i < 4; ++i) { const int p = tid + 512 * i, k = p >> 5, c8 = (p & 31) * 8; *(FLAS u32x4*)(lds + img_off(k, c8)) = tv[i]; } }
    __syncthreads();
    f32x16 re = {}, im = {};
    { const int vb = (int)(unsigned)(uintptr_t)lds + att::v_rd_base(lane) + wave * 512;
      const s16x4 l0 = tr_read<rd_off(0, 0)>(vb), h0 = tr_read<rd_off(0, 1)>(vb), l1 = tr_read<rd_off(1, 0)>(vb), h1 = tr_read<rd_off(1, 1)>(vb);
      const s16x4 l2 = tr_read<rd_off(2, 0)>(vb), h2 = tr_read<rd_off(2, 1)>(vb), l3 = tr_read<rd_off(3, 0)>(vb), h3 = tr_read<rd_off(3, 1)>(vb);
      asm volatile("s_waitcnt lgkmcnt(0)" ::: "memory"); __builtin_amdgcn_sched_barrier(0);
      re = __builtin_amdgcn_mfma_f32_32x32x16_bf16(F1[0][0], FFT_PK(l0, h0), re, 0, 0, 0); im = __builtin_amdgcn_mfma_f32_32x32x16_bf16(F1[1][0], FFT_PK(l0, h0), im, 0, 0, 0);
      re = __builtin_amdgcn_mfma_f32_32x32x16_bf16(F1[0][1], FFT_PK(l1, h1), re, 0, 0, 0); im = __builtin_amdgcn_mfma_f32_32x32x16_bf16(F1[1][1], FFT_PK(l1, h1), im, 0, 0, 0);
      re = __builtin_amdgcn_mfma_f32_32x32x16_bf16(F1[0][2], FFT_PK(l2, h2), re, 0, 0, 0); im = __builtin_amdgcn_mfma_f32_32x32x16_bf16(F1[1][2], FFT_PK(l2, h2), im, 0, 0, 0);
      re = __builtin_amdgcn_mfma_f32_32x32x16_bf16(F1[0][3], FFT_PK(l3, h3), re, 0, 0, 0); im = __builtin_amdgcn_mfma_f32_32x32x16_bf16(F1[1][3], FFT_PK(l3, h3), im, 0, 0, 0); }
    bf16_t* dst = I1 + (size_t)(b * 32) * 128 * 256 + (size_t)s2 * 256 + 32 * wave + r32;
#pragma unroll
    for (int r = 0; r < 16; ++r) { const int k1 = crow(r, hi); const float rev = (float)((k1 * s2) & 2047) * (1.f / 2048.f); const float ct = __builtin_amdgcn_cosf(rev), st = __builtin_amdgcn_sinf(rev);
        const float ar = re[r] * ct + im[r] * st, ai = im[r] * ct - re[r] * st; const unsigned w = pk2f(ar, ai);
        dst[(size_t)k1 * 128 * 256] = (bf16_t)(w & 0xffffu); dst[(size_t)k1 * 128 * 256 + 64 * 256] = (bf16_t)(w >> 16); }
    __syncthreads();
}

__device__ __forceinline__ void stage2_item(int b, int k1, const bf16_t* __restrict__ I1, bf16_t* __restrict__ OC, FLAS unsigned char* lds) {
    int tid_o = threadIdx.x; asm volatile("" : "+v"(tid_o));
    const int tid = tid_o, wave = __builtin_amdgcn_readfirstlane(tid >> 6), lane = tid & 63, r32 = lane & 31, hi = lane >> 5;
    const bf16_t* src = I1 + (size_t)(b * 32 + k1) * 128 * 256;
    { u32x4 tv[8];
#pragma unroll
      for (int i = 0; i < 8; ++i) { const int p = tid + 512 * i, k = p >> 5, c8 = (p & 31) * 8; tv[i] = *(const u32x4*)(src + (size_t)k * 256 + c8); }
#pragma unroll
      for (int i = 0; i < 8; ++i) { const int p = tid + 512 * i, k = p >> 5, c8 = (p & 31) * 8; *(FLAS u32x4*)(lds + img_off(k, c8)) = tv[i]; } }
    f32x16 y0 = {}, y1 = {};
    __syncthreads();
    const int vb = (int)(unsigned)(uintptr_t)lds + att::v_rd_base(lane) + wave * 512, vb2 = vb + 32768;
    bf16x8 F2[2][8];
#pragma unroll
    for (int ks = 0; ks < 8; ++ks) { float c0[8], c1[8];
#pragma unroll
        for (int j = 0; j < 8; ++j) { const int k = 16 * ks + 8 * hi + j, s2 = k & 63; const float r0 = (float)((r32 * s2) & 63) * (1.f / 64.f), r1 = (float)(((32 + r32) * s2) & 63) * (1.f / 64.f);
            c0[j] = (k >> 6) ? __builtin_amdgcn_sinf(r0) : __builtin_amdgcn_cosf(r0); c1[j] = (k >> 6) ? __builtin_amdgcn_sinf(r1) : __builtin_amdgcn_cosf(r1); }
        u32x4 w0 = {pk2f(c0[0], c0[1]), pk2f(c0[2], c0[3]), pk2f(c0[4], c0[5]), pk2f(c0[6], c0[7])}, w1 = {pk2f(c1[0], c1[1]), pk2f(c1[2], c1[3]), pk2f(c1[4], c1[5]), pk2f(c1[6], c1[7])};
        F2[0][ks] = *reinterpret_cast<bf16x8*>(&w0); F2[1][ks] = *reinterpret_cast<bf16x8*>(&w1); }
#define FFT_STEP(ks) do { \
      const s16x4 lo_ = tr_read<rd_off((ks) & 3, 0)>((ks) < 4 ? vb : vb2), hi_ = tr_read<rd_off((ks) & 3, 1)>((ks) < 4 ? vb : vb2); asm volatile("s_waitcnt lgkmcnt(0)" ::: "memory"); __builtin_amdgcn_sched_barrier(0); \
      y0 = __builtin_amdgcn_mfma_f32_32x32x16_bf16(F2[0][ks], FFT_PK(lo_, hi_), y0, 0, 0, 0); y1 = __builtin_amdgcn_mfma_f32_32x32x16_bf16(F2[1][ks], FFT_PK(lo_, hi_), y1, 0, 0, 0); } while (0)
    FFT_STEP(0); FFT_STEP(1); FFT_STEP(2); FFT_STEP(3); FFT_STEP(4); FFT_STEP(5); FFT_STEP(6); FFT_STEP(7);
#undef FFT_STEP
    bf16_t* dst = OC + (size_t)(b * 2048 + k1) * 1024 + 512 + 32 * wave + r32;
#pragma unroll
    for (int r = 0; r < 16; ++r) { const int k2 = crow(r, hi); const unsigned w = pk2f(y0[r], y1[r]);
        dst[(size_t)(32 * k2) * 1024] = (bf16_t)(w & 0xffffu); dst[(size_t)(32 * (32 + k2)) * 1024] = (bf16_t)(w >> 16); }
    __syncthreads();
}
#undef FFT_PK
#undef FLAS
}
namespace pro {
#define PLAS __attribute__((address_space(3)))
typedef float f32x4 __attribute__((ext_vector_type(4)));
typedef unsigned u32x4 __attribute__((ext_vector_type(4)));
__device__ __forceinline__ unsigned pk2(float lo, float hi) { unsigned r; asm volatile("v_cvt_pk_bf16_f32 %0, %1, %2" : "=v"(r) : "v"(lo), "v"(hi)); return r; }
__device__ __forceinline__ float lo_f(unsigned w) { return __uint_as_float(w << 16); }
__device__ __forceinline__ float hi_f(unsigned w) { return __uint_as_float(w & 0xffff0000u); }
template <bool SUMS, int STRIDE> __device__ __forceinline__ void tile_emit(int K, bf16_t* WT, const float* gain, const float* lnb, float (&a1)[4], float (&a2)[4], const PLAS float* scr, int lane) {
    const int c = lane & 7; float gk[8], bk[8];
#pragma unroll
    for (int q = 0; q < 8; ++q) { gk[q] = gain ? gain[8 * c + q] : 1.f; bk[q] = lnb ? lnb[8 * c + q] : 0.f; }
#pragma unroll
    for (int j = 0; j < 4; ++j) { const int n = (lane >> 3) + 8 * j; const PLAS float* s = scr + (8 * c) * STRIDE + n; float v[8];
#pragma unroll
        for (int q = 0; q < 8; ++q) v[q] = s[q * STRIDE];
        u32x4 o; o.x = pk2(v[0] * gk[0], v[1] * gk[1]); o.y = pk2(v[2] * gk[2], v[3] * gk[3]); o.z = pk2(v[4] * gk[4], v[5] * gk[5]); o.w = pk2(v[6] * gk[6], v[7] * gk[7]);
        *(u32x4*)(WT + (size_t)n * K + 8 * c) = o;
        if (SUMS) { float p1 = (lo_f(o.x) + hi_f(o.x)) + (lo_f(o.y) + hi_f(o.y)) + (lo_f(o.z) + hi_f(o.z)) + (lo_f(o.w) + hi_f(o.w)); float p2 = 0.f;
#pragma unroll
            for (int q = 0; q < 8; ++q) p2 += bk[q] * v[q];
            p1 = xadd<1>(p1); p2 = xadd<1>(p2); p1 = xadd<2>(p1); p2 = xadd<2>(p2); p1 = xadd<4>(p1); p2 = xadd<4>(p2);
            a1[j] += p1; a2[j] += p2; }
    }
    asm volatile("s_waitcnt lgkmcnt(0)" ::: "memory");
}
__device__ __forceinline__ void tile_dma(const float* W, int N, PLAS float* scr, int lane) {
    const float* src = W + (size_t)(lane >> 3) * N + (lane & 7) * 4;
#pragma unroll
    for (int i = 0; i < 8; ++i) __builtin_amdgcn_global_load_lds((const unsigned*)(src + (size_t)(8 * i) * N), (PLAS unsigned*)(scr + i * 256), 16, 0, 0);
}
template <bool SUMS, class Val> __device__ __forceinline__ void tile_item(const Val& val, int K, bf16_t* WT, const float* gain, const float* lnb, float (&a1)[4], float (&a2)[4], PLAS float* scr, int lane) {
#pragma unroll 2
    for (int i = 0; i < 32; ++i) { const int kk = 2 * i + (lane >> 5); scr[kk * 33 + (lane & 31)] = val(kk, lane & 31); }
    asm volatile("s_waitcnt lgkmcnt(0)" ::: "memory");
    tile_emit<SUMS, 33>(K, WT, gain, lnb, a1, a2, scr, lane);
}
struct ValPlain { static constexpr int BATCH = 32; const float* W; int N; __device__ __forceinline__ float operator()(int kk, int j) const { return W[(size_t)kk * N + j]; } };
struct ValGate { static constexpr int BATCH = 2; const float* W; const float* w2; __device__ __forceinline__ float operator()(int kk, int j) const {
    const float* wr = W + (size_t)kk * cfg::INW; float a = 0.f;
#pragma unroll
    for (int r = 0; r < 16; ++r) a += wr[r] * w2[r * 128 + j]; return a; } };

__device__ __forceinline__ void fold_item(int item, unsigned char* ws, const float* w_in, const float* fw, const float* lng, const float* lnb, PLAS unsigned char* lds, int tid) {
    const int l = item >> 5, g = (item >> 3) & 3, part = (item >> 2) & 1, kq = item & 3;
    PLAS float* M = (PLAS float*)lds;
    { const int c = tid >> 3, e0 = (tid & 7) * 8; float acc[8];
#pragma unroll
      for (int q = 0; q < 8; ++q) acc[q] = 0.f;
      const float* w = fw + (size_t)((l * 4 + g) * 64) * 64 + e0;
      for (int k2 = 0; k2 < 64; ++k2) { float rev = (float)((k2 * c) & 63) * (1.f / 64.f); asm volatile("" : "+v"(rev)); const float tr = part ? __builtin_amdgcn_sinf(rev) : __builtin_amdgcn_cosf(rev);
          const f32x4 w0 = *(const f32x4*)(w + k2 * 64), w1 = *(const f32x4*)(w + k2 * 64 + 4);
#pragma unroll
          for (int q = 0; q < 4; ++q) { acc[q] += tr * w0[q]; acc[4 + q] += tr * w1[q]; } }
      const float sc = 0.00276213586400995f;
#pragma unroll
      for (int q = 0; q < 8; ++q) M[c * 64 + e0 + q] = acc[q] * sc; }
    __syncthreads();
    PLAS float* Wl = (PLAS float*)(lds + 16384);
    { const float* wsrc = w_in + ((size_t)l * 1024 + kq * 256) * cfg::INW + 1536 + 64 * g; f32x4 tv[8];
#pragma unroll
      for (int i = 0; i < 8; ++i) tv[i] = *(const f32x4*)(wsrc + (size_t)((tid >> 4) + 32 * i) * cfg::INW + (tid & 15) * 4);
#pragma unroll
      for (int i = 0; i < 8; ++i) *(PLAS f32x4*)(Wl + ((tid >> 4) + 32 * i) * 64 + (tid & 15) * 4) = tv[i]; }
    __syncthreads();
    { const int e = tid & 63, kg = tid >> 6, k0 = kq * 256 + kg * 32, np = 1536 + part * 256 + g * 64 + e; float mc[64];
#pragma unroll
      for (int c = 0; c < 64; ++c) mc[c] = M[c * 64 + e];
      bf16_t* dst = (bf16_t*)(ws + cfg::WS_WIN + l * cfg::SZ_WIN) + (size_t)np * 1024 + k0; float s1 = 0.f, s2 = 0.f;
      for (int kb = 0; kb < 4; ++kb) { float o[8];
#pragma unroll
          for (int q = 0; q < 8; ++q) { const int k = k0 + kb * 8 + q; const PLAS f32x4* wr = (const PLAS f32x4*)(Wl + (kg * 32 + kb * 8 + q) * 64); float a = 0.f;
#pragma unroll
              for (int c4 = 0; c4 < 16; ++c4) { const f32x4 w4 = wr[c4]; a += w4[0] * mc[4 * c4] + w4[1] * mc[4 * c4 + 1] + w4[2] * mc[4 * c4 + 2] + w4[3] * mc[4 * c4 + 3]; }
              o[q] = a * (lng ? lng[k] : 1.f); s2 += lnb ? lnb[k] * a : 0.f; }
          u32x4 w; w.x = pk2(o[0], o[1]); w.y = pk2(o[2], o[3]); w.z = pk2(o[4], o[5]); w.w = pk2(o[6], o[7]); *(u32x4*)(dst + kb * 8) = w;
          s1 += (lo_f(w.x) + hi_f(w.x)) + (lo_f(w.y) + hi_f(w.y)) + (lo_f(w.z) + hi_f(w.z)) + (lo_f(w.w) + hi_f(w.w)); }
      __syncthreads();
      PLAS float* red = (PLAS float*)lds; red[(kg * 64 + e) * 2] = s1; red[(kg * 64 + e) * 2 + 1] = s2;
      __syncthreads();
      if (kg == 0) { float t1 = 0.f, t2 = 0.f;
#pragma unroll
          for (int w = 0; w < 8; ++w) { t1 += red[(w * 64 + e) * 2]; t2 += red[(w * 64 + e) * 2 + 1]; }
          float* fp = (float*)(ws + cfg::V_MF) + (size_t)((l * 4 + kq) * 2) * 512 + part * 256 + g * 64 + e; fp[0] = t1; fp[512] = t2; } }
    __syncthreads();
}

struct Inputs { const float *x, *w_in, *fw, *gw2, *w_out, *ln1g, *ln1b, *wg, *wu, *wd, *ln2g, *ln2b; };
__device__ __forceinline__ void prologue(unsigned char* ws, const Inputs& in, PLAS unsigned char* lds, int vcu, int G) {
    int tid_o = threadIdx.x; asm volatile("" : "+v"(tid_o));
    const int tid = tid_o, wave = __builtin_amdgcn_readfirstlane(tid >> 6), lane = tid & 63;
    const float* x = in.x; const float* w_in = in.w_in; const float* fw = in.fw; const float* gw2 = in.gw2; const float* w_out = in.w_out; const float* ln1g = in.ln1g; const float* ln1b = in.ln1b;
    const float* wg = in.wg; const float* wu = in.wu; const float* wd = in.wd; const float* ln2g = in.ln2g; const float* ln2b = in.ln2b;
    if (vcu < 64) { const int l = vcu >> 5; fold_item(vcu, ws, w_in, fw, l ? ln2g : (const float*)nullptr, l ? ln2b : (const float*)nullptr, lds, tid); }
    PLAS float* scr = (PLAS float*)(lds + wave * 16384); PLAS float* scr1 = scr + 2048; PLAS float* redw = (PLAS float*)(lds + 131072 + 1024 + wave * 256);
    const int gw = vcu * 8 + wave, NGW = G * 8;
    for (int it = vcu; it < 512; it += G) {
        const int l = it >> 8, r = it & 255; float a1[4] = {0.f, 0.f, 0.f, 0.f}, a2[4] = {0.f, 0.f, 0.f, 0.f}; float* c1o; float* c2o;
        const int k0 = wave * 64, k1 = k0 + 512;
        if (r < 80) { const int nb = r; const float* lngb = l ? ln2g : (const float*)nullptr; const float* lnbb = l ? ln2b : (const float*)nullptr;
            bf16_t* Wt = (bf16_t*)(ws + cfg::WS_WIN + l * cfg::SZ_WIN);
            if (nb < 72) { int np0, src;
                if (nb < 32) { const int pn = nb >> 3, p = (nb & 7) * 32, wc = (p >> 5) & 3, bj = p >> 7; np0 = pn * 256 + p; src = (pn >> 1) * 512 + (pn & 1) * 256 + 64 * wc + 32 * bj; }
                else if (nb < 48) { np0 = 1024 + (nb - 32) * 32; src = np0; }
                else { np0 = 2048 + (nb - 48) * 32; src = 1792 + (nb - 48) * 32; }
                tile_dma(w_in + ((size_t)l * 1024 + k0) * cfg::INW + src, cfg::INW, scr, lane); tile_dma(w_in + ((size_t)l * 1024 + k1) * cfg::INW + src, cfg::INW, scr1, lane);
                asm volatile("s_waitcnt vmcnt(0)" ::: "memory");
                tile_emit<true, 32>(1024, Wt + (size_t)np0 * 1024 + k0, lngb ? lngb + k0 : lngb, lnbb ? lnbb + k0 : lnbb, a1, a2, scr, lane);
                tile_emit<true, 32>(1024, Wt + (size_t)np0 * 1024 + k1, lngb ? lngb + k1 : lngb, lnbb ? lnbb + k1 : lnbb, a1, a2, scr1, lane);
                c1o = (float*)(ws + cfg::V_C1IN) + l * cfg::NIN + np0; c2o = (float*)(ws + cfg::V_C2IN) + l * cfg::NIN + np0;
            } else { const int p0 = (nb - 72) * 32, dir = p0 >> 7, kk0 = p0 & 127, np0 = 2816 + p0;
                for (int kb = wave; kb < 16; kb += 8) { const int kq = kb * 64; ValGate v{w_in + ((size_t)l * 1024 + kq) * cfg::INW + 2560 + 16 * dir, gw2 + (size_t)((l * 2 + dir) * 16) * 128 + kk0};
                    tile_item<true>(v, 1024, Wt + (size_t)np0 * 1024 + kq, lngb ? lngb + kq : lngb, lnbb ? lnbb + kq : lnbb, a1, a2, scr, lane); }
                c1o = (float*)(ws + cfg::V_C1IN) + l * cfg::NIN + np0; c2o = (float*)(ws + cfg::V_C2IN) + l * cfg::NIN + np0; }
        } else { const int nb = r - 80, np0 = nb * 32, pn = np0 >> 8, p = np0 & 255, bj = p >> 7, f0 = 128 * pn + (p & 127);
            const float* W = (bj ? wu : wg) + (size_t)l * 1024 * cfg::FF + f0; bf16_t* Wt = (bf16_t*)(ws + cfg::WS_WGU + l * cfg::SZ_WGU) + (size_t)np0 * 1024;
            tile_dma(W + (size_t)k0 * cfg::FF, cfg::FF, scr, lane); tile_dma(W + (size_t)k1 * cfg::FF, cfg::FF, scr1, lane);
            asm volatile("s_waitcnt vmcnt(0)" ::: "memory");
            tile_emit<true, 32>(1024, Wt + k0, ln1g + l * 1024 + k0, ln1b + l * 1024 + k0, a1, a2, scr, lane);
            tile_emit<true, 32>(1024, Wt + k1, ln1g + l * 1024 + k1, ln1b + l * 1024 + k1, a1, a2, scr1, lane);
            c1o = (float*)(ws + cfg::V_C1GU) + l * cfg::NGU + np0; c2o = (float*)(ws + cfg::V_C2GU) + l * cfg::NGU + np0; }
        if ((lane & 7) == 0) {
#pragma unroll
            for (int j = 0; j < 4; ++j) { const int n = (lane >> 3) + 8 * j; redw[n * 2] = a1[j]; redw[n * 2 + 1] = a2[j]; } }
        __syncthreads();
        if (wave == 0 && lane < 32) { float t1 = 0.f, t2 = 0.f;
#pragma unroll
            for (int w = 0; w < 8; ++w) { const PLAS float* rw = (const PLAS float*)(lds + 131072 + 1024 + w * 256); t1 += rw[lane * 2]; t2 += rw[lane * 2 + 1]; }
            c1o[lane] = t1; c2o[lane] = t2; }
        __syncthreads();
    }
    constexpr int I_OUT = 32 * 16, I_DN = 32 * 44, I_L = I_OUT + I_DN;
    for (int it = gw; it < 2 * I_L; it += 2 * NGW) {
        const float* Ws[2]; int Ns[2], Ks[2]; bf16_t* Wd[2]; float d1[4], d2[4];
#pragma unroll
        for (int q = 0; q < 2; ++q) { const int itq = it + q * NGW; const int ic = itq < 2 * I_L ? itq : it; const int l = ic / I_L; int r = ic - l * I_L;
            if (r < I_OUT) { const int nb = r >> 4, kb = r & 15, k0 = kb * 64, n0 = nb * 32; Ws[q] = w_out + ((size_t)l * 1024 + k0) * 1024 + n0; Ns[q] = 1024; Ks[q] = 1024;
                Wd[q] = (bf16_t*)(ws + cfg::WS_WOUT + l * cfg::SZ_WOUT) + (size_t)n0 * 1024 + k0; }
            else { r -= I_OUT; const int nb = r / 44, kb = r - nb * 44, k0 = kb * 64, n0 = nb * 32; Ws[q] = wd + ((size_t)l * cfg::FF + k0) * 1024 + n0; Ns[q] = 1024; Ks[q] = cfg::FF;
                Wd[q] = (bf16_t*)(ws + cfg::WS_WDN + l * cfg::SZ_WDN) + (size_t)n0 * cfg::FF + k0; } }
        tile_dma(Ws[0], Ns[0], scr, lane); tile_dma(Ws[1], Ns[1], scr1, lane);
        asm volatile("s_waitcnt vmcnt(0)" ::: "memory");
        tile_emit<false, 32>(Ks[0], Wd[0], (const float*)nullptr, (const float*)nullptr, d1, d2, scr, lane);
        if (it + NGW < 2 * I_L) tile_emit<false, 32>(Ks[1], Wd[1], (const float*)nullptr, (const float*)nullptr, d1, d2, scr1, lane);
    }
    const int xw = (vcu - 64) * 8 + wave, NXW = (G - 64) * 8;
    if (vcu >= 64 && G > 64)
    for (int m = xw; m < cfg::T; m += 4 * NXW) {
        f32x4 v[4][4];
#pragma unroll
        for (int q = 0; q < 4; ++q) { const int mr = (m + q * NXW) < cfg::T ? (m + q * NXW) : m; const f32x4* xr = (const f32x4*)(x + (size_t)mr * 1024) + lane;
#pragma unroll
            for (int j = 0; j < 4; ++j) v[q][j] = xr[64 * j]; }
#pragma unroll
        for (int q = 0; q < 4; ++q) { const int mr = (m + q * NXW) < cfg::T ? (m + q * NXW) : m; unsigned long long* o8 = (unsigned long long*)((bf16_t*)(ws + cfg::WS_XB) + (size_t)mr * 1024) + lane;
#pragma unroll
            for (int j = 0; j < 4; ++j) o8[64 * j] = (unsigned long long)pk2(v[q][j][0], v[q][j][1]) | ((unsigned long long)pk2(v[q][j][2], v[q][j][3]) << 32); } }
    for (int i = gw * 64 + lane; i < 2048 * 32; i += NGW * 64) { const int pos = i >> 5, f = i & 31; const float inv = exp2f(-(float)f * (13.287712379549449f / 32.f)); const float ang = (float)pos * inv;
        double rv = (double)ang * 0.15915494309189535; rv -= floor(rv); const float rev = (float)rv;
        ((float*)(ws + cfg::V_ROPEC))[i] = __builtin_amdgcn_cosf(rev); ((float*)(ws + cfg::V_ROPES))[i] = __builtin_amdgcn_sinf(rev); }
}
#undef PLAS
}
constexpr int NWAVES = 8;
constexpr int RING_OFF = 0, RING_BYTES = 131072;
constexpr int LDSCTL_OFF = RING_BYTES, MISC_OFF = LDSCTL_OFF + 320;
constexpr int RSL_OFF = 131072 + 4096;
constexpr int LDS_BYTES = 147456;
constexpr int CW_BAR = 4096;
constexpr int CODE_PREWARM_BYTES = 192 * 1024;
constexpr int CW_GBAR = 8192, GBAR_STRIDE = 4096;
constexpr size_t CTL_ZERO_BYTES = 192 * 1024;
#define GAS __attribute__((address_space(1)))
#define LAS __attribute__((address_space(3)))
typedef GAS unsigned gu32;
#define RLX_AGENT __ATOMIC_RELAXED, __HIP_MEMORY_SCOPE_AGENT
#define XB_TMO      128
#define XB_XCNT(j)  (256  + 64 * (j))
#define XB_XSUB(j)  (1280 + 64 * (j))
#define XB_XGEN(j)  (2304 + 64 * (j))
#define XB_TOP      3328
#define XB_TOPGEN   3392
#define XCD_BAR_WORDS 3456
#define XB_SPIN_CAP (1u << 18)

__device__ __forceinline__ unsigned xb_ld(unsigned* p)              { return __hip_atomic_load(p, __ATOMIC_RELAXED, __HIP_MEMORY_SCOPE_AGENT); }
__device__ __forceinline__ unsigned xb_add(unsigned* p, unsigned v) { return __hip_atomic_fetch_add(p, v, __ATOMIC_RELAXED, __HIP_MEMORY_SCOPE_AGENT); }
__device__ __forceinline__ unsigned xb_xcc_id() { return (unsigned)__builtin_amdgcn_s_getreg((3 << 11) | 20) & 0xFu; }
#define XB_SPIN(cond, bar) do { unsigned _sp = 0; while (cond) { __builtin_amdgcn_s_sleep(1); \
    if ((++_sp & 255u) == 0u) { if (xb_ld(&(bar)[XB_TMO])) break; if (_sp > XB_SPIN_CAP) { atomicAdd(&(bar)[XB_TMO], 1u); break; } } } } while (0)

struct XcdBarrier {
    unsigned* bar; unsigned x; unsigned total; unsigned same_l2_ok;
    volatile LAS unsigned* st;
};

__device__ __forceinline__ XcdBarrier xcd_barrier_post(unsigned* bar, volatile LAS unsigned* st, unsigned total) {
    XcdBarrier b; b.bar = bar; b.x = xb_xcc_id(); b.st = st; b.total = total; b.same_l2_ok = 0u;
    if (threadIdx.x == 0) (void)xb_add(&bar[XB_XCNT(b.x)], 1u);
    return b;
}
__device__ __forceinline__ void xcd_barrier_complete(unsigned* bar, unsigned x, unsigned G, unsigned& nloc, unsigned& nx) {
    unsigned sum, cnt, mine, sp = 0u;
    for (;;) {
        sum = 0u; cnt = 0u; mine = 0u;
#pragma unroll
        for (unsigned j = 0; j < 16; ++j) { const unsigned c = xb_ld(&bar[XB_XCNT(j)]); sum += c; cnt += (c > 0u) ? 1u : 0u; mine = (j == x) ? c : mine; }
        if (sum == G) break;
        __builtin_amdgcn_s_sleep(1);
        if ((++sp & 255u) == 0u) { if (xb_ld(&bar[XB_TMO])) break; if (sp > XB_SPIN_CAP) { atomicAdd(&bar[XB_TMO], 1u); break; } }
    }
    nloc = mine > 0u ? mine : 1u; nx = cnt > 0u ? cnt : 1u;
}

__device__ __forceinline__ void xcd_barrier(const XcdBarrier& b) {
    asm volatile("s_waitcnt vmcnt(0)" ::: "memory");
    __syncthreads();
    if (threadIdx.x == 0) {
        unsigned* bar = b.bar;
        __builtin_amdgcn_s_waitcnt(0);
        unsigned nloc = b.st[0], nx = b.st[1];
        if (nloc == 0u) { xcd_barrier_complete(bar, b.x, b.total, nloc, nx); b.st[0] = nloc; b.st[1] = nx; }
        const unsigned old = xb_add(&bar[XB_XSUB(b.x)], 1u);
        const unsigned gen = old / nloc;
        if (old + 1u == (gen + 1u) * nloc) {
            if (!(b.same_l2_ok && nx == 1u)) {
            __builtin_amdgcn_fence(__ATOMIC_RELEASE, "agent");
            asm volatile("s_waitcnt vmcnt(0)" ::: "memory");
            const unsigned og = xb_add(&bar[XB_TOP], 1u);
            const unsigned tg = og / nx;
            if (og + 1u == (tg + 1u) * nx) xb_add(&bar[XB_TOPGEN], 1u);
            else XB_SPIN(xb_ld(&bar[XB_TOPGEN]) == tg, bar);
            }
            __builtin_amdgcn_fence(__ATOMIC_ACQUIRE, "agent");
            xb_add(&bar[XB_XGEN(b.x)], 1u);
            asm volatile("s_waitcnt vmcnt(0)" ::: "memory");
        } else {
            XB_SPIN(xb_ld(&bar[XB_XGEN(b.x)]) == gen, bar);
            __builtin_amdgcn_fence(__ATOMIC_ACQUIRE, "agent");
            asm volatile("s_waitcnt vmcnt(0)" ::: "memory");
        }
    }
    __syncthreads();
}


#define FILL_RSL(STP) do { pg8::Unit u0_; if (S.next(0, u0_)) { int tq_ = threadIdx.x; asm volatile("" : "+v"(tq_)); const int row_ = u0_.pm * 256 + (tq_ >> 1), hf_ = tq_ & 1; \
    typedef float f32x4_ __attribute__((ext_vector_type(4))); typedef float f32x2_ __attribute__((ext_vector_type(2))); \
    const f32x4_* sp_ = (const f32x4_*)((STP) + (size_t)row_ * 32 + hf_ * 16); const f32x4_ x0 = sp_[0], x1 = sp_[1], x2 = sp_[2], x3 = sp_[3]; \
    float sm_ = ((x0[0] + x0[2]) + (x1[0] + x1[2])) + ((x2[0] + x2[2]) + (x3[0] + x3[2])), sq_ = ((x0[1] + x0[3]) + (x1[1] + x1[3])) + ((x2[1] + x2[3]) + (x3[1] + x3[3])); \
    sm_ = xadd<1>(sm_); sq_ = xadd<1>(sq_); const float mu_ = sm_ * (1.f / 1024.f), rstd_ = rsqrtf(fmaxf(sq_ * (1.f / 1024.f) - mu_ * mu_, 0.f) + EPS); \
    if (hf_ == 0) *(LAS f32x2_*)(ldsl + RSL_OFF + 8 * (tq_ >> 1)) = (f32x2_){rstd_, -rstd_ * mu_}; } \
    __syncthreads(); } while (0)

enum { PH_PRO = 0, PH_IN = 1, PH_ATT = 2, PH_MIXB = 3, PH_OUT = 4, PH_GU = 5, PH_DN = 6, PH_FIN = 13, N_PHASES = 14 };
struct MArgs { const float* in[16]; float* out; unsigned char* ws; int ph_lo, ph_hi, li, pad; };

__global__ void __launch_bounds__(NWAVES * 64, 2) mk_fwd(MArgs a) {
    extern __shared__ __attribute__((aligned(128))) unsigned char lds[];
    LAS unsigned char* ldsl = (LAS unsigned char*)lds;
    volatile LAS unsigned* MISC = (volatile LAS unsigned*)(ldsl + MISC_OFF);
    const int tid = threadIdx.x;
    const int G = gridDim.x, bx = blockIdx.x, vcu = (G % 8 == 0) ? (bx % 8) * (G / 8) + bx / 8 : bx;
    unsigned char* ws = a.ws;
    typedef unsigned pw_u32x4 __attribute__((ext_vector_type(4))); pw_u32x4 pw_v = {0u, 0u, 0u, 0u};
    { unsigned long long pc_; asm volatile("s_getpc_b64 %0" : "=s"(pc_)); const unsigned off_ = (unsigned)(((bx >> 3) * (NWAVES * 64) + tid) * 16);
      if (CODE_PREWARM_BYTES > 0 && off_ < (unsigned)CODE_PREWARM_BYTES) pw_v = *(const volatile pw_u32x4*)((const char*)(pc_ & ~63ull) + off_); }
    for (int u = tid; u < (LDS_BYTES - LDSCTL_OFF) / 4; u += NWAVES * 64) ((LAS unsigned*)(ldsl + LDSCTL_OFF))[u] = 0u;
    __syncthreads();
    XcdBarrier bar; bar.bar = (unsigned*)(ws + WS_CTL) + CW_BAR + a.li * XCD_BAR_WORDS; bar.x = 0; bar.st = nullptr; bar.total = (unsigned)G; bar.same_l2_ok = 0u;
    if (a.ph_hi - a.ph_lo > 1) bar = xcd_barrier_post((unsigned*)(ws + WS_CTL) + CW_BAR + a.li * XCD_BAR_WORDS, MISC + 8, (unsigned)G);
    const bool grp_ok = (G % 8 == 0) && (a.ph_hi - a.ph_lo > 1);
    XcdBarrier gbar = bar;
    if (grp_ok) { gbar = xcd_barrier_post((unsigned*)(ws + WS_CTL) + CW_GBAR + (bx & 7) * GBAR_STRIDE, MISC + 10, (unsigned)(G / 8)); gbar.same_l2_ok = 1u; }
    const int G0 = G, bx0 = bx, vcu0 = vcu; unsigned char* const ws0 = ws;
    for (int ph = a.ph_lo; ph < a.ph_hi; ++ph) {
        int G = G0, bx = bx0, vcu = vcu0; unsigned zo = 0u; asm volatile("" : "+s"(G), "+s"(bx), "+s"(vcu), "+s"(zo)); unsigned char* ws = ws0 + zo;
        const int l = (ph >= 1 && ph <= 12) ? (ph - 1) / 6 : 0;
        const int kind = (ph == 0) ? PH_PRO : (ph == PH_FIN ? PH_FIN : 1 + (ph - 1) % 6);
        if (kind == PH_PRO) {
            { pro::Inputs pin{a.in[0], a.in[1], a.in[4], a.in[5], a.in[8], a.in[9], a.in[10], a.in[11], a.in[12], a.in[13], a.in[14], a.in[15]}; pro::prologue(ws, pin, ldsl + RING_OFF, vcu, G); }
            asm volatile("" :: "v"(pw_v));
        } else if (kind == PH_IN) {
            pg8::Gemm g{(const bf16_t*)(ws + WS_XB), (const bf16_t*)(ws + WS_WIN + l * SZ_WIN), T, NIN, D}; pg8::StaticOrder S; S.init(T, NIN, G, bx);
            if (l) FILL_RSL((const float*)(ws + WS_ST2));
            pg8::FEpiIn E{ws, a.in[6] + l * 256, l, (const LAS float*)(ldsl + RSL_OFF)};
            pg8::gemm_phase<pg8::FEpiIn, pg8::StaticOrder, true, true>(ldsl + RING_OFF, g, S, E);
        } else if (kind == PH_ATT) {
            for (int i = 0; i < 2; ++i) { const int idx = vcu * 2 + i; if (idx >= 512) break; const int bh = idx >> 4, qb = idx & 15;
                att::attn_unit(bh >> 2, bh & 3, qb, (const bf16_t*)(ws + WS_Q), (const bf16_t*)(ws + WS_K), (const bf16_t*)(ws + WS_V), (bf16_t*)(ws + WSB_OC + (size_t)(bh >> 2) * DLT_OC), a.in[2] + l * 256, a.in[3] + l * 128, l, (char*)lds + RING_OFF); }
            if (vcu * 2 + 1 < 512) {
                typedef unsigned u32x4_ __attribute__((ext_vector_type(4))); u32x4_ tva[4], tvb[4]; const int ia = vcu * 2, ib = ia + 1;
                fft::stage1_load(tva, ia >> 6, ia & 63, (const bf16_t*)(ws + WS_TAB)); fft::stage1_load(tvb, ib >> 6, ib & 63, (const bf16_t*)(ws + WS_TAB));
                fft::stage1_item(ia >> 6, ia & 63, tva, (bf16_t*)(ws + WS_XT), ldsl + RING_OFF); fft::stage1_item(ib >> 6, ib & 63, tvb, (bf16_t*)(ws + WS_XT), ldsl + RING_OFF); }
            if (vcu < 256) gla::gla_a_item(vcu >> 5, (vcu >> 3) & 3, vcu & 7, ws, ldsl + RING_OFF);
        } else if (kind == PH_MIXB) {
            if (vcu < 256) fft::stage2_item(vcu >> 5, vcu & 31, (const bf16_t*)(ws + WS_XT), (bf16_t*)(ws + WSB_OC + (size_t)(vcu >> 5) * DLT_OC), ldsl + RING_OFF);
            if (vcu < 256) gla::gla_b_item(vcu >> 5, (vcu >> 3) & 3, vcu & 7, ws, a.in[7] + l * 64, (bf16_t*)(ws + WSB_OC + (size_t)(vcu >> 5) * DLT_OC), ldsl + RING_OFF);
        } else if (kind == PH_OUT) {
            pg8::Gemm g{(const bf16_t*)(ws + WSB_OC + (size_t)(bx & 7) * DLT_OC), (const bf16_t*)(ws + WS_WOUT + l * SZ_WOUT), T, D, D}; pg8::StaticOrder S; S.init(T, D, G, bx);
            if (l) FILL_RSL((const float*)(ws + WS_ST2));
            pg8::FEpiRes E{l ? (const LAS float*)(ldsl + RSL_OFF) : (const LAS float*)nullptr, a.in[14] + (l ? l - 1 : 0) * 1024, a.in[15] + (l ? l - 1 : 0) * 1024, (bf16_t*)(ws + WS_XB), (float*)(ws + WS_ST1)};
            pg8::gemm_phase<pg8::FEpiRes, pg8::StaticOrder, true, true>(ldsl + RING_OFF, g, S, E);
        } else if (kind == PH_GU) {
            pg8::Gemm g{(const bf16_t*)(ws + WS_XB), (const bf16_t*)(ws + WS_WGU + l * SZ_WGU), T, NGU, D}; pg8::StaticOrder S; S.init(T, NGU, G, bx);
            FILL_RSL((const float*)(ws + WS_ST1));
            pg8::FEpiGU E{(const LAS float*)(ldsl + RSL_OFF), (const float*)(ws + V_C1GU) + l * NGU, (const float*)(ws + V_C2GU) + l * NGU, (bf16_t*)(ws + WS_ACT)};
            pg8::gemm_phase<pg8::FEpiGU, pg8::StaticOrder, true, true>(ldsl + RING_OFF, g, S, E);
        } else if (kind == PH_DN) {
            pg8::Gemm g{(const bf16_t*)(ws + WS_ACT), (const bf16_t*)(ws + WS_WDN + l * SZ_WDN), T, D, FF}; pg8::StaticOrder S; S.init(T, D, G, bx);
            FILL_RSL((const float*)(ws + WS_ST1));
            pg8::FEpiRes E{(const LAS float*)(ldsl + RSL_OFF), a.in[9] + l * 1024, a.in[10] + l * 1024, (bf16_t*)(ws + WS_XB), (float*)(ws + WS_ST2)};
            pg8::gemm_phase<pg8::FEpiRes, pg8::StaticOrder, true, true>(ldsl + RING_OFF, g, S, E);
        } else if (kind == PH_FIN) {
            const float* g2 = a.in[14] + 1024; const float* b2v = a.in[15] + 1024; const float* ST2 = (const float*)(ws + WS_ST2); const bf16_t* XB = (const bf16_t*)(ws + WS_XB); float* Y2 = a.out;
            int tid_f = threadIdx.x; asm volatile("" : "+v"(tid_f)); const int lane = tid_f & 63, wave = __builtin_amdgcn_readfirstlane(tid_f >> 6);
            typedef float f32x4 __attribute__((ext_vector_type(4))); typedef unsigned u32x2 __attribute__((ext_vector_type(2)));
            f32x4 gg[4], bq[4];
#pragma unroll
            for (int j = 0; j < 4; ++j) { gg[j] = *((const f32x4*)g2 + lane + 64 * j); bq[j] = *((const f32x4*)b2v + lane + 64 * j); }
            const bool grp_rows = (G % 8 == 0) && (S % ((G / 8) * NWAVES) == 0);
            const int r_first = grp_rows ? (bx & 7) * S + (bx >> 3) * NWAVES + wave : vcu * NWAVES + wave, r_step = grp_rows ? (G / 8) * NWAVES : G * NWAVES, r_end = grp_rows ? (bx & 7) * S + S : T;
            for (int row = r_first; row < r_end; row += r_step) { const RowStat rs = row_stat(ST2, row);
                const u32x2* xr = (const u32x2*)(XB + (size_t)row * 1024) + lane; f32x4* yr = (f32x4*)(Y2 + (size_t)row * 1024) + lane;
#pragma unroll
                for (int j = 0; j < 4; ++j) { const u32x2 w = xr[64 * j]; const f32x4 v = {__uint_as_float(w.x << 16), __uint_as_float(w.x & 0xffff0000u), __uint_as_float(w.y << 16), __uint_as_float(w.y & 0xffff0000u)};
                    yr[64 * j] = (v - rs.mu) * rs.rstd * gg[j] + bq[j]; } }
        }
        if (ph + 1 < a.ph_hi) { const bool local = grp_ok && kind != PH_PRO; if (local) xcd_barrier(gbar); else xcd_barrier(bar); }
    }
}

static void launch_frame(const MArgs& base, int lo, int hi, int grid, hipStream_t stream, int li = 0) {
    MArgs a = base; a.ph_lo = lo; a.ph_hi = hi; a.li = li;
    hipLaunchKernelGGL(mk_fwd, dim3(grid), dim3(NWAVES * 64), LDS_BYTES, stream, a);
}
extern "C" void kernel_launch(void* const* d_in, const int* in_sizes, int n_in, void* d_out, int out_size, void* d_ws, size_t ws_size, hipStream_t stream) {
    static int grid = 0;
    if (grid == 0) {
        if (n_in != 16 || in_sizes[0] != T * D || out_size != T * D || ws_size < WS_END) { fprintf(stderr, "kernel_launch: unexpected shapes (n_in %d, in0 %d, out %d, ws %zu)\n", n_in, n_in > 0 ? in_sizes[0] : -1, out_size, ws_size); grid = -1; return; }
        int dev = 0, cus = 0, per_cu = 0;
        if (hipGetDevice(&dev) != hipSuccess || hipDeviceGetAttribute(&cus, hipDeviceAttributeMultiprocessorCount, dev) != hipSuccess) { grid = -1; return; }
        if (hipFuncSetAttribute((const void*)mk_fwd, hipFuncAttributeMaxDynamicSharedMemorySize, LDS_BYTES) != hipSuccess) { fprintf(stderr, "kernel_launch: hipFuncSetAttribute failed\n"); grid = -1; return; }
        if (hipOccupancyMaxActiveBlocksPerMultiprocessor(&per_cu, (const void*)mk_fwd, NWAVES * 64, LDS_BYTES) != hipSuccess || per_cu < 1) { fprintf(stderr, "kernel_launch: occupancy query says %d workgroups per CU\n", per_cu); per_cu = 1; }
        (void)hipGetLastError();
        grid = cus;
        if (grid != 256) { fprintf(stderr, "kernel_launch: this kernel's work split is built for the 256 CUs of an MI355X, found %d; nothing launched\n", cus); grid = -1; return; }
    }
    if (grid < 0) return;
    const float* x = (const float*)d_in[0]; const float* w_in = (const float*)d_in[1]; const float* dlam = (const float*)d_in[2]; const float* dng = (const float*)d_in[3];
    const float* fw = (const float*)d_in[4]; const float* gw2 = (const float*)d_in[5]; const float* gb2 = (const float*)d_in[6]; const float* gng = (const float*)d_in[7];
    const float* w_out = (const float*)d_in[8]; const float* ln1g = (const float*)d_in[9]; const float* ln1b = (const float*)d_in[10];
    const float* wg = (const float*)d_in[11]; const float* wu = (const float*)d_in[12]; const float* wd = (const float*)d_in[13]; const float* ln2g = (const float*)d_in[14]; const float* ln2b = (const float*)d_in[15];
    char* ws = (char*)d_ws;
    float* ropec = (float*)(ws + V_ROPEC); float* ropes = (float*)(ws + V_ROPES); float* MF = (float*)(ws + V_MF);
    float* c1in = (float*)(ws + V_C1IN); float* c2in = (float*)(ws + V_C2IN); float* c1gu = (float*)(ws + V_C1GU); float* c2gu = (float*)(ws + V_C2GU);
    bf16_t* TAB = (bf16_t*)(ws + WS_TAB); bf16_t* XB = (bf16_t*)(ws + WS_XB);
    bf16_t* Q = (bf16_t*)(ws + WS_Q); bf16_t* K = (bf16_t*)(ws + WS_K); bf16_t* V = (bf16_t*)(ws + WS_V);
    bf16_t* GQK = (bf16_t*)(ws + WS_GQK); bf16_t* GV = (bf16_t*)(ws + WS_GV); bf16_t* GR = (bf16_t*)(ws + WS_GR); float* GL = (float*)(ws + WS_GL);
    bf16_t* OC = (bf16_t*)(ws + WS_OC); float* OF = (float*)(ws + WS_OF);
    (void)hipMemsetAsync(ws + WS_CTL, 0, CTL_ZERO_BYTES, stream);
    MArgs base{}; for (int i = 0; i < 16; ++i) base.in[i] = (const float*)d_in[i]; base.out = (float*)d_out; base.ws = (unsigned char*)d_ws;
    launch_frame(base, 0, N_PHASES, grid, stream, 0);
}
```

Baseline: 1.170 ms.

## Split attention-phase barrier, trim attention syncs, rebalance weight prep, buffer stores

Bundles several unrelated tweaks. In the attention phase, FFT stage1 and GLA work now run before attention and signal a split arrive, so the next phase only waits on that counter. The attention inner loop keeps only the barrier its mode needs, and the XCD barrier skips agent fences when all participants share an L2. Prologue weight transposition is repartitioned for 256 CUs with two tiles per workgroup, LDS tile loads are rotated to avoid bank conflicts, and several global stores become raw buffer stores. The final layernorm batches four rows per wave and recomputes stats with a warp reduction, and code pages are rewarmed during barriers. The relaxed fences and split barrier add risk of memory-ordering bugs.

```diff
diff --git a/kernel.hip b/kernel.hip
--- a/kernel.hip
+++ b/kernel.hip
@@ -346,6 +346,7 @@
         asm volatile("" : "+v"(fr), "+v"(fq));
         const int cw = 32 * wc + 8 * fq, row0 = u.pm * BM + 64 * wr + fr; const float* c1p = c1 + u.pn * 256 + cw; const float* c2p = c2 + u.pn * 256 + cw;
         typedef float f32x2 __attribute__((ext_vector_type(2)));
+        const __amdgpu_buffer_rsrc_t act_rsrc = __builtin_amdgcn_make_buffer_rsrc(ACT, 0, cfg::T * cfg::FF * 2, 0x00020000);
         f32x4 k1[2][2], k2[2][2];
 #pragma unroll
         for (int bj = 0; bj < 2; ++bj)
@@ -357,7 +358,8 @@
             for (int n = 0; n < 2; ++n) { const f32x4 hg = rs[0] * acc[ai][0][m][n] + (rs[1] * k1[0][n] + k2[0][n]), hu = rs[0] * acc[ai][1][m][n] + (rs[1] * k1[1][n] + k2[1][n]);
 #pragma unroll
                 for (int e = 0; e < 4; ++e) a[n][e] = fsilu(hg[e]) * hu[e]; }
-            st8nt(ACT + (size_t)(row0 + 128 * ai + 16 * m) * cfg::FF + 128 * u.pn + cw, a[0], a[1]); }
+            { u32x4 w; w.x = cvt_pk_bf16(a[0][0], a[0][1]); w.y = cvt_pk_bf16(a[0][2], a[0][3]); w.z = cvt_pk_bf16(a[1][0], a[1][1]); w.w = cvt_pk_bf16(a[1][2], a[1][3]);
+              __builtin_amdgcn_raw_buffer_store_b128(w, act_rsrc, (unsigned)(((size_t)(row0 + 128 * ai + 16 * m) * cfg::FF + 128 * u.pn + cw) * 2), 0, 16); } }
     }
 };
 struct FEpiFour {
@@ -514,19 +516,21 @@
     *(bf16x8*)(K_lds + ATT_KSWZ(kr, kc * 2)) = k0; *(bf16x8*)(K_lds + ATT_KSWZ(32 + kr, kc * 2)) = k1;
     *(bf16x8*)(K_lds + SHM_K + ATT_KSWZ(kr, kc * 2)) = k2; *(bf16x8*)(K_lds + SHM_K + ATT_KSWZ(32 + kr, kc * 2)) = k3; }
   __syncthreads();
-  if (mp) __syncthreads();
-  ATT_QK(0); __syncthreads();
+#define ATT_BAR_M() do { if (mp) __syncthreads(); } while (0)
+#define ATT_BAR_V() do { if (!mp) __syncthreads(); } while (0)
+  ATT_QK(0); ATT_BAR_M();
   for (int p = 0; p + 2 < NT; p += 2) {
-    ATT_VSEG(0, p);           __syncthreads();
-    ATT_MSEG(0, 1, true);     __syncthreads();
-    ATT_VSEG(1, p + 1);       __syncthreads();
-    ATT_MSEG(1, 0, true);     __syncthreads();
+    ATT_VSEG(0, p);           ATT_BAR_V();
+    ATT_MSEG(0, 1, true);     ATT_BAR_M();
+    ATT_VSEG(1, p + 1);       ATT_BAR_V();
+    ATT_MSEG(1, 0, true);     ATT_BAR_M();
   }
-  ATT_VSEG(0, NT - 2);   __syncthreads();
-  ATT_MSEG(0, 1, true);   __syncthreads();
-  ATT_VSEG(1, NT - 1);   __syncthreads();
-  ATT_MSEG(1, 0, false);  __syncthreads();
-  if (!mp) __syncthreads();
+  ATT_VSEG(0, NT - 2);   ATT_BAR_V();
+  ATT_MSEG(0, 1, true);   ATT_BAR_M();
+  ATT_VSEG(1, NT - 1);   ATT_BAR_V();
+  ATT_MSEG(1, 0, false);
+#undef ATT_BAR_M
+#undef ATT_BAR_V
   const float lp0 = lamp[lane], lp1 = lamp[64 + lane], lp2 = lamp[128 + lane], lp3 = lamp[192 + lane];
   float gq[4];
 #pragma unroll
@@ -826,14 +830,15 @@
 __device__ __forceinline__ float hi_f(unsigned w) { return __uint_as_float(w & 0xffff0000u); }
 template <bool SUMS, int STRIDE> __device__ __forceinline__ void tile_emit(int K, bf16_t* WT, const float* gain, const float* lnb, float (&a1)[4], float (&a2)[4], const PLAS float* scr, int lane) {
     const int c = lane & 7; float gk[8], bk[8];
+    const __amdgpu_buffer_rsrc_t wt_rsrc = __builtin_amdgcn_make_buffer_rsrc(WT, 0, 0x7ffffff0, 0x00020000);
 #pragma unroll
     for (int q = 0; q < 8; ++q) { gk[q] = gain ? gain[8 * c + q] : 1.f; bk[q] = lnb ? lnb[8 * c + q] : 0.f; }
 #pragma unroll
-    for (int j = 0; j < 4; ++j) { const int n = (lane >> 3) + 8 * j; const PLAS float* s = scr + (8 * c) * STRIDE + n; float v[8];
+    for (int j = 0; j < 4; ++j) { const int n = (lane >> 3) + 8 * j; const PLAS float* s = scr + (8 * c) * STRIDE + (STRIDE == 32 ? 4 * (((n >> 2) - c) & 7) + (n & 3) : n); float v[8];
 #pragma unroll
         for (int q = 0; q < 8; ++q) v[q] = s[q * STRIDE];
         u32x4 o; o.x = pk2(v[0] * gk[0], v[1] * gk[1]); o.y = pk2(v[2] * gk[2], v[3] * gk[3]); o.z = pk2(v[4] * gk[4], v[5] * gk[5]); o.w = pk2(v[6] * gk[6], v[7] * gk[7]);
-        *(u32x4*)(WT + (size_t)n * K + 8 * c) = o;
+        __builtin_amdgcn_raw_buffer_store_b128(o, wt_rsrc, (unsigned)(((size_t)n * K + 8 * c) * 2), 0, 16);
         if (SUMS) { float p1 = (lo_f(o.x) + hi_f(o.x)) + (lo_f(o.y) + hi_f(o.y)) + (lo_f(o.z) + hi_f(o.z)) + (lo_f(o.w) + hi_f(o.w)); float p2 = 0.f;
 #pragma unroll
             for (int q = 0; q < 8; ++q) p2 += bk[q] * v[q];
@@ -843,9 +848,9 @@
     asm volatile("s_waitcnt lgkmcnt(0)" ::: "memory");
 }
 __device__ __forceinline__ void tile_dma(const float* W, int N, PLAS float* scr, int lane) {
-    const float* src = W + (size_t)(lane >> 3) * N + (lane & 7) * 4;
-#pragma unroll
-    for (int i = 0; i < 8; ++i) __builtin_amdgcn_global_load_lds((const unsigned*)(src + (size_t)(8 * i) * N), (PLAS unsigned*)(scr + i * 256), 16, 0, 0);
+    const float* src = W + (size_t)(lane >> 3) * N;
+#pragma unroll
+    for (int i = 0; i < 8; ++i) __builtin_amdgcn_global_load_lds((const unsigned*)(src + (size_t)(8 * i) * N + (((lane & 7) + i) & 7) * 4), (PLAS unsigned*)(scr + i * 256), 16, 0, 0);
 }
 template <bool SUMS, class Val> __device__ __forceinline__ void tile_item(const Val& val, int K, bf16_t* WT, const float* gain, const float* lnb, float (&a1)[4], float (&a2)[4], PLAS float* scr, int lane) {
 #pragma unroll 2
@@ -911,40 +916,50 @@
     const float* wg = in.wg; const float* wu = in.wu; const float* wd = in.wd; const float* ln2g = in.ln2g; const float* ln2b = in.ln2b;
     if (vcu < 64) { const int l = vcu >> 5; fold_item(vcu, ws, w_in, fw, l ? ln2g : (const float*)nullptr, l ? ln2b : (const float*)nullptr, lds, tid); }
     PLAS float* scr = (PLAS float*)(lds + wave * 16384); PLAS float* scr1 = scr + 2048; PLAS float* redw = (PLAS float*)(lds + 131072 + 1024 + wave * 256);
-    const int gw = vcu * 8 + wave, NGW = G * 8;
-    for (int it = vcu; it < 512; it += G) {
-        const int l = it >> 8, r = it & 255; float a1[4] = {0.f, 0.f, 0.f, 0.f}, a2[4] = {0.f, 0.f, 0.f, 0.f}; float* c1o; float* c2o;
-        const int k0 = wave * 64, k1 = k0 + 512;
-        if (r < 80) { const int nb = r; const float* lngb = l ? ln2g : (const float*)nullptr; const float* lnbb = l ? ln2b : (const float*)nullptr;
-            bf16_t* Wt = (bf16_t*)(ws + cfg::WS_WIN + l * cfg::SZ_WIN);
-            if (nb < 72) { int np0, src;
-                if (nb < 32) { const int pn = nb >> 3, p = (nb & 7) * 32, wc = (p >> 5) & 3, bj = p >> 7; np0 = pn * 256 + p; src = (pn >> 1) * 512 + (pn & 1) * 256 + 64 * wc + 32 * bj; }
-                else if (nb < 48) { np0 = 1024 + (nb - 32) * 32; src = np0; }
-                else { np0 = 2048 + (nb - 48) * 32; src = 1792 + (nb - 48) * 32; }
-                tile_dma(w_in + ((size_t)l * 1024 + k0) * cfg::INW + src, cfg::INW, scr, lane); tile_dma(w_in + ((size_t)l * 1024 + k1) * cfg::INW + src, cfg::INW, scr1, lane);
+    const bool gate_wg3 = (G == 256) && (((vcu + 64) & 127) >= 36) && (((vcu + 64) & 127) < 40);
+    const int gw = (G == 256) ? (gate_wg3 ? 0x40000000 : (vcu - (vcu > 103 ? 4 : 0) - (vcu > 231 ? 4 : 0)) * 8 + wave) : vcu * 8 + wave, NGW = (G == 256) ? (G - 8) * 8 : G * 8;
+    if (G == 256) {
+        const int l = vcu >> 7, P = (vcu + 64) & 127; float a1[2][4], a2[2][4];     PLAS float* redp = (PLAS float*)(lds + 131072 + 1024 + wave * 512);
+#pragma unroll
+        for (int q = 0; q < 2; ++q)
+#pragma unroll
+            for (int j = 0; j < 4; ++j) { a1[q][j] = 0.f; a2[q][j] = 0.f; }
+        int np0A, np0B; float* c1b; float* c2b;
+        if (P < 40) { const float* lngb = l ? ln2g : (const float*)nullptr; const float* lnbb = l ? ln2b : (const float*)nullptr;
+            bf16_t* Wt = (bf16_t*)(ws + cfg::WS_WIN + l * cfg::SZ_WIN); c1b = (float*)(ws + cfg::V_C1IN) + l * cfg::NIN; c2b = (float*)(ws + cfg::V_C2IN) + l * cfg::NIN;
+            if (P < 36) { int srcA;
+                if (P < 16) { const int pn = P >> 2, wc = P & 3; np0A = pn * 256 + 32 * wc; np0B = np0A + 128; srcA = (pn >> 1) * 512 + (pn & 1) * 256 + 64 * wc; }
+                else if (P < 24) { np0A = 1024 + (P - 16) * 64; np0B = np0A + 32; srcA = np0A; }
+                else { np0A = 2048 + (P - 24) * 64; np0B = np0A + 32; srcA = 1792 + (P - 24) * 64; }
+                const float* Wsrc = w_in + (size_t)l * 1024 * cfg::INW + srcA;
+                for (int kh = 0; kh < 2; ++kh) { const int k0 = (wave + 8 * kh) * 64;
+                    tile_dma(Wsrc + (size_t)k0 * cfg::INW, cfg::INW, scr, lane); tile_dma(Wsrc + (size_t)k0 * cfg::INW + 32, cfg::INW, scr1, lane);
+                    asm volatile("s_waitcnt vmcnt(0)" ::: "memory");
+                    tile_emit<true, 32>(1024, Wt + (size_t)np0A * 1024 + k0, lngb ? lngb + k0 : lngb, lnbb ? lnbb + k0 : lnbb, a1[0], a2[0], scr, lane);
+                    tile_emit<true, 32>(1024, Wt + (size_t)np0B * 1024 + k0, lngb ? lngb + k0 : lngb, lnbb ? lnbb + k0 : lnbb, a1[1], a2[1], scr1, lane); }
+            } else { const int p0A = (P - 36) * 64; np0A = 2816 + p0A; np0B = np0A + 32;
+#pragma unroll
+                for (int q = 0; q < 2; ++q) { const int p0 = p0A + 32 * q, dir = p0 >> 7, kk0 = p0 & 127, np0 = 2816 + p0;
+                    for (int kb = wave; kb < 16; kb += 8) { const int kq = kb * 64; ValGate v{w_in + ((size_t)l * 1024 + kq) * cfg::INW + 2560 + 16 * dir, gw2 + (size_t)((l * 2 + dir) * 16) * 128 + kk0};
+                        tile_item<true>(v, 1024, Wt + (size_t)np0 * 1024 + kq, lngb ? lngb + kq : lngb, lnbb ? lnbb + kq : lnbb, a1[q], a2[q], scr, lane); } } }
+        } else { const int nbA = 2 * (P - 40); np0A = nbA * 32; np0B = np0A + 32; const int pn = np0A >> 8, p = np0A & 255, bj = p >> 7, f0 = 128 * pn + (p & 127);
+            const float* Wsrc = (bj ? wu : wg) + (size_t)l * 1024 * cfg::FF + f0; bf16_t* Wt = (bf16_t*)(ws + cfg::WS_WGU + l * cfg::SZ_WGU);
+            c1b = (float*)(ws + cfg::V_C1GU) + l * cfg::NGU; c2b = (float*)(ws + cfg::V_C2GU) + l * cfg::NGU;
+            for (int kh = 0; kh < 2; ++kh) { const int k0 = (wave + 8 * kh) * 64;
+                tile_dma(Wsrc + (size_t)k0 * cfg::FF, cfg::FF, scr, lane); tile_dma(Wsrc + (size_t)k0 * cfg::FF + 32, cfg::FF, scr1, lane);
                 asm volatile("s_waitcnt vmcnt(0)" ::: "memory");
-                tile_emit<true, 32>(1024, Wt + (size_t)np0 * 1024 + k0, lngb ? lngb + k0 : lngb, lnbb ? lnbb + k0 : lnbb, a1, a2, scr, lane);
-                tile_emit<true, 32>(1024, Wt + (size_t)np0 * 1024 + k1, lngb ? lngb + k1 : lngb, lnbb ? lnbb + k1 : lnbb, a1, a2, scr1, lane);
-                c1o = (float*)(ws + cfg::V_C1IN) + l * cfg::NIN + np0; c2o = (float*)(ws + cfg::V_C2IN) + l * cfg::NIN + np0;
-            } else { const int p0 = (nb - 72) * 32, dir = p0 >> 7, kk0 = p0 & 127, np0 = 2816 + p0;
-                for (int kb = wave; kb < 16; kb += 8) { const int kq = kb * 64; ValGate v{w_in + ((size_t)l * 1024 + kq) * cfg::INW + 2560 + 16 * dir, gw2 + (size_t)((l * 2 + dir) * 16) * 128 + kk0};
-                    tile_item<true>(v, 1024, Wt + (size_t)np0 * 1024 + kq, lngb ? lngb + kq : lngb, lnbb ? lnbb + kq : lnbb, a1, a2, scr, lane); }
-                c1o = (float*)(ws + cfg::V_C1IN) + l * cfg::NIN + np0; c2o = (float*)(ws + cfg::V_C2IN) + l * cfg::NIN + np0; }
-        } else { const int nb = r - 80, np0 = nb * 32, pn = np0 >> 8, p = np0 & 255, bj = p >> 7, f0 = 128 * pn + (p & 127);
-            const float* W = (bj ? wu : wg) + (size_t)l * 1024 * cfg::FF + f0; bf16_t* Wt = (bf16_t*)(ws + cfg::WS_WGU + l * cfg::SZ_WGU) + (size_t)np0 * 1024;
-            tile_dma(W + (size_t)k0 * cfg::FF, cfg::FF, scr, lane); tile_dma(W + (size_t)k1 * cfg::FF, cfg::FF, scr1, lane);
-            asm volatile("s_waitcnt vmcnt(0)" ::: "memory");
-            tile_emit<true, 32>(1024, Wt + k0, ln1g + l * 1024 + k0, ln1b + l * 1024 + k0, a1, a2, scr, lane);
-            tile_emit<true, 32>(1024, Wt + k1, ln1g + l * 1024 + k1, ln1b + l * 1024 + k1, a1, a2, scr1, lane);
-            c1o = (float*)(ws + cfg::V_C1GU) + l * cfg::NGU + np0; c2o = (float*)(ws + cfg::V_C2GU) + l * cfg::NGU + np0; }
+                tile_emit<true, 32>(1024, Wt + (size_t)np0A * 1024 + k0, ln1g + l * 1024 + k0, ln1b + l * 1024 + k0, a1[0], a2[0], scr, lane);
+                tile_emit<true, 32>(1024, Wt + (size_t)np0B * 1024 + k0, ln1g + l * 1024 + k0, ln1b + l * 1024 + k0, a1[1], a2[1], scr1, lane); } }
         if ((lane & 7) == 0) {
 #pragma unroll
-            for (int j = 0; j < 4; ++j) { const int n = (lane >> 3) + 8 * j; redw[n * 2] = a1[j]; redw[n * 2 + 1] = a2[j]; } }
+            for (int q = 0; q < 2; ++q)
+#pragma unroll
+                for (int j = 0; j < 4; ++j) { const int n = (lane >> 3) + 8 * j; redp[(q * 32 + n) * 2] = a1[q][j]; redp[(q * 32 + n) * 2 + 1] = a2[q][j]; } }
         __syncthreads();
-        if (wave == 0 && lane < 32) { float t1 = 0.f, t2 = 0.f;
-#pragma unroll
-            for (int w = 0; w < 8; ++w) { const PLAS float* rw = (const PLAS float*)(lds + 131072 + 1024 + w * 256); t1 += rw[lane * 2]; t2 += rw[lane * 2 + 1]; }
-            c1o[lane] = t1; c2o[lane] = t2; }
+        if (wave == 0) { float t1 = 0.f, t2 = 0.f;
+#pragma unroll
+            for (int w = 0; w < 8; ++w) { const PLAS float* rw = (const PLAS float*)(lds + 131072 + 1024 + w * 512); t1 += rw[lane * 2]; t2 += rw[lane * 2 + 1]; }
+            const int col = (lane < 32 ? np0A : np0B) + (lane & 31); c1b[col] = t1; c2b[col] = t2; }
         __syncthreads();
     }
     constexpr int I_OUT = 32 * 16, I_DN = 32 * 44, I_L = I_OUT + I_DN;
@@ -961,21 +976,21 @@
         tile_emit<false, 32>(Ks[0], Wd[0], (const float*)nullptr, (const float*)nullptr, d1, d2, scr, lane);
         if (it + NGW < 2 * I_L) tile_emit<false, 32>(Ks[1], Wd[1], (const float*)nullptr, (const float*)nullptr, d1, d2, scr1, lane);
     }
-    const int xw = (vcu - 64) * 8 + wave, NXW = (G - 64) * 8;
-    if (vcu >= 64 && G > 64)
+    const int pq_ = (vcu + 64) & 127; const bool gate_wg = pq_ >= 36 && pq_ < 40;
+    const int xw = (vcu - 64 - (vcu > 103 ? 4 : 0) - (vcu > 231 ? 4 : 0)) * 8 + wave, NXW = (G - 72) * 8;
+    if (vcu >= 64 && !gate_wg && G == 256)
     for (int m = xw; m < cfg::T; m += 4 * NXW) {
         f32x4 v[4][4];
 #pragma unroll
-        for (int q = 0; q < 4; ++q) { const int mr = (m + q * NXW) < cfg::T ? (m + q * NXW) : m; const f32x4* xr = (const f32x4*)(x + (size_t)mr * 1024) + lane;
-#pragma unroll
-            for (int j = 0; j < 4; ++j) v[q][j] = xr[64 * j]; }
-#pragma unroll
-        for (int q = 0; q < 4; ++q) { const int mr = (m + q * NXW) < cfg::T ? (m + q * NXW) : m; unsigned long long* o8 = (unsigned long long*)((bf16_t*)(ws + cfg::WS_XB) + (size_t)mr * 1024) + lane;
-#pragma unroll
-            for (int j = 0; j < 4; ++j) o8[64 * j] = (unsigned long long)pk2(v[q][j][0], v[q][j][1]) | ((unsigned long long)pk2(v[q][j][2], v[q][j][3]) << 32); } }
-    for (int i = gw * 64 + lane; i < 2048 * 32; i += NGW * 64) { const int pos = i >> 5, f = i & 31; const float inv = exp2f(-(float)f * (13.287712379549449f / 32.f)); const float ang = (float)pos * inv;
-        double rv = (double)ang * 0.15915494309189535; rv -= floor(rv); const float rev = (float)rv;
-        ((float*)(ws + cfg::V_ROPEC))[i] = __builtin_amdgcn_cosf(rev); ((float*)(ws + cfg::V_ROPES))[i] = __builtin_amdgcn_sinf(rev); }
+        for (int q = 0; q < 4; ++q) { const int mr = (m + q * NXW) < cfg::T ? (m + q * NXW) : m; const f32x4* xr = (const f32x4*)(x + (size_t)mr * 1024) + 2 * lane;
+#pragma unroll
+            for (int j = 0; j < 2; ++j) { v[q][2 * j] = xr[128 * j]; v[q][2 * j + 1] = xr[128 * j + 1]; } }
+        const __amdgpu_buffer_rsrc_t xb_rsrc = __builtin_amdgcn_make_buffer_rsrc(ws + cfg::WS_XB, 0, cfg::T * 1024 * 2, 0x00020000);
+#pragma unroll
+        for (int q = 0; q < 4; ++q) { const int mr = (m + q * NXW) < cfg::T ? (m + q * NXW) : m;
+#pragma unroll
+            for (int j = 0; j < 2; ++j) { u32x4 o; o.x = pk2(v[q][2 * j][0], v[q][2 * j][1]); o.y = pk2(v[q][2 * j][2], v[q][2 * j][3]); o.z = pk2(v[q][2 * j + 1][0], v[q][2 * j + 1][1]); o.w = pk2(v[q][2 * j + 1][2], v[q][2 * j + 1][3]);
+                __builtin_amdgcn_raw_buffer_store_b128(o, xb_rsrc, (unsigned)((mr * 1024 + 8 * (lane + 64 * j)) * 2), 0, 16); } } }
 }
 #undef PLAS
 }
@@ -985,7 +1000,7 @@
 constexpr int RSL_OFF = 131072 + 4096;
 constexpr int LDS_BYTES = 147456;
 constexpr int CW_BAR = 4096;
-constexpr int CODE_PREWARM_BYTES = 192 * 1024;
+constexpr int CODE_PREWARM_BYTES = 202 * 1024;
 constexpr int CW_GBAR = 8192, GBAR_STRIDE = 4096;
 constexpr size_t CTL_ZERO_BYTES = 192 * 1024;
 #define GAS __attribute__((address_space(1)))
@@ -1030,18 +1045,25 @@
     nloc = mine > 0u ? mine : 1u; nx = cnt > 0u ? cnt : 1u;
 }
 
-__device__ __forceinline__ void xcd_barrier(const XcdBarrier& b) {
+struct NoMid { __device__ __forceinline__ void operator()() const {} };
+template <class Mid = NoMid>
+__device__ __forceinline__ void xcd_barrier(const XcdBarrier& b, const Mid& mid = Mid()) {
     asm volatile("s_waitcnt vmcnt(0)" ::: "memory");
     __syncthreads();
+    mid();
     if (threadIdx.x == 0) {
         unsigned* bar = b.bar;
         __builtin_amdgcn_s_waitcnt(0);
         unsigned nloc = b.st[0], nx = b.st[1];
         if (nloc == 0u) { xcd_barrier_complete(bar, b.x, b.total, nloc, nx); b.st[0] = nloc; b.st[1] = nx; }
-        const unsigned old = xb_add(&bar[XB_XSUB(b.x)], 1u);
+        const bool fast = b.same_l2_ok && nx == 1u;
+        unsigned old;
+        if (fast) { unsigned* ap_ = &bar[XB_XSUB(b.x)]; const unsigned one_ = 1u;
+            asm volatile("global_atomic_add %0, %1, %2, off sc0\n\tbuffer_inv sc1\n\ts_waitcnt vmcnt(1)" : "=&v"(old) : "v"(ap_), "v"(one_) : "memory"); }
+        else old = xb_add(&bar[XB_XSUB(b.x)], 1u);
         const unsigned gen = old / nloc;
         if (old + 1u == (gen + 1u) * nloc) {
-            if (!(b.same_l2_ok && nx == 1u)) {
+            if (!fast) {
             __builtin_amdgcn_fence(__ATOMIC_RELEASE, "agent");
             asm volatile("s_waitcnt vmcnt(0)" ::: "memory");
             const unsigned og = xb_add(&bar[XB_TOP], 1u);
@@ -1049,14 +1071,37 @@
             if (og + 1u == (tg + 1u) * nx) xb_add(&bar[XB_TOPGEN], 1u);
             else XB_SPIN(xb_ld(&bar[XB_TOPGEN]) == tg, bar);
             }
-            __builtin_amdgcn_fence(__ATOMIC_ACQUIRE, "agent");
+            if (!fast) __builtin_amdgcn_fence(__ATOMIC_ACQUIRE, "agent");
             xb_add(&bar[XB_XGEN(b.x)], 1u);
             asm volatile("s_waitcnt vmcnt(0)" ::: "memory");
         } else {
             XB_SPIN(xb_ld(&bar[XB_XGEN(b.x)]) == gen, bar);
-            __builtin_amdgcn_fence(__ATOMIC_ACQUIRE, "agent");
+            if (!fast) __builtin_amdgcn_fence(__ATOMIC_ACQUIRE, "agent");
             asm volatile("s_waitcnt vmcnt(0)" ::: "memory");
         }
+    }
+    __syncthreads();
+}
+#define XB_SPLIT 3520
+__device__ __forceinline__ void xcd_split_arrive(const XcdBarrier& b) {
+    asm volatile("s_waitcnt vmcnt(0)" ::: "memory");
+    __syncthreads();
+    if (threadIdx.x == 0) {
+        const bool fast = b.same_l2_ok && b.st[0] != 0u && b.st[1] == 1u;
+        if (!fast) { __builtin_amdgcn_fence(__ATOMIC_RELEASE, "agent"); asm volatile("s_waitcnt vmcnt(0)" ::: "memory"); }
+        (void)xb_add(&b.bar[XB_SPLIT], 1u);
+        if (fast) asm volatile("buffer_inv sc1" ::: "memory");
+    }
+}
+template <class Mid = NoMid>
+__device__ __forceinline__ void xcd_split_wait(const XcdBarrier& b, unsigned target, const Mid& mid = Mid()) {
+    mid();
+    if (threadIdx.x == 0) {
+        unsigned* bar = b.bar;
+        XB_SPIN(xb_ld(&bar[XB_SPLIT]) < target, bar);
+        const bool fast = b.same_l2_ok && b.st[0] != 0u && b.st[1] == 1u;
+        if (!fast) __builtin_amdgcn_fence(__ATOMIC_ACQUIRE, "agent");
+        asm volatile("s_waitcnt vmcnt(0)" ::: "memory");
     }
     __syncthreads();
 }
@@ -1081,8 +1126,9 @@
     const int G = gridDim.x, bx = blockIdx.x, vcu = (G % 8 == 0) ? (bx % 8) * (G / 8) + bx / 8 : bx;
     unsigned char* ws = a.ws;
     typedef unsigned pw_u32x4 __attribute__((ext_vector_type(4))); pw_u32x4 pw_v = {0u, 0u, 0u, 0u};
-    { unsigned long long pc_; asm volatile("s_getpc_b64 %0" : "=s"(pc_)); const unsigned off_ = (unsigned)(((bx >> 3) * (NWAVES * 64) + tid) * 16);
-      if (CODE_PREWARM_BYTES > 0 && off_ < (unsigned)CODE_PREWARM_BYTES) pw_v = *(const volatile pw_u32x4*)((const char*)(pc_ & ~63ull) + off_); }
+    unsigned long long pc_; asm volatile("s_getpc_b64 %0" : "=s"(pc_)); const char* const code0 = (const char*)(pc_ & ~63ull);
+    { const unsigned off_ = (unsigned)(((bx >> 3) * (NWAVES * 64) + tid) * 16);
+      if (CODE_PREWARM_BYTES > 0 && off_ < (unsigned)CODE_PREWARM_BYTES) pw_v = *(const volatile pw_u32x4*)(code0 + off_); }
     for (int u = tid; u < (LDS_BYTES - LDSCTL_OFF) / 4; u += NWAVES * 64) ((LAS unsigned*)(ldsl + LDSCTL_OFF))[u] = 0u;
     __syncthreads();
     XcdBarrier bar; bar.bar = (unsigned*)(ws + WS_CTL) + CW_BAR + a.li * XCD_BAR_WORDS; bar.x = 0; bar.st = nullptr; bar.total = (unsigned)G; bar.same_l2_ok = 0u;
@@ -1104,13 +1150,14 @@
             pg8::FEpiIn E{ws, a.in[6] + l * 256, l, (const LAS float*)(ldsl + RSL_OFF)};
             pg8::gemm_phase<pg8::FEpiIn, pg8::StaticOrder, true, true>(ldsl + RING_OFF, g, S, E);
         } else if (kind == PH_ATT) {
-            for (int i = 0; i < 2; ++i) { const int idx = vcu * 2 + i; if (idx >= 512) break; const int bh = idx >> 4, qb = idx & 15;
-                att::attn_unit(bh >> 2, bh & 3, qb, (const bf16_t*)(ws + WS_Q), (const bf16_t*)(ws + WS_K), (const bf16_t*)(ws + WS_V), (bf16_t*)(ws + WSB_OC + (size_t)(bh >> 2) * DLT_OC), a.in[2] + l * 256, a.in[3] + l * 128, l, (char*)lds + RING_OFF); }
             if (vcu * 2 + 1 < 512) {
                 typedef unsigned u32x4_ __attribute__((ext_vector_type(4))); u32x4_ tva[4], tvb[4]; const int ia = vcu * 2, ib = ia + 1;
                 fft::stage1_load(tva, ia >> 6, ia & 63, (const bf16_t*)(ws + WS_TAB)); fft::stage1_load(tvb, ib >> 6, ib & 63, (const bf16_t*)(ws + WS_TAB));
                 fft::stage1_item(ia >> 6, ia & 63, tva, (bf16_t*)(ws + WS_XT), ldsl + RING_OFF); fft::stage1_item(ib >> 6, ib & 63, tvb, (bf16_t*)(ws + WS_XT), ldsl + RING_OFF); }
             if (vcu < 256) gla::gla_a_item(vcu >> 5, (vcu >> 3) & 3, vcu & 7, ws, ldsl + RING_OFF);
+            if (grp_ok) xcd_split_arrive(gbar);
+            for (int i = 0; i < 2; ++i) { const int idx = vcu * 2 + i; if (idx >= 512) break; const int bh = idx >> 4, qb = idx & 15;
+                att::attn_unit(bh >> 2, bh & 3, qb, (const bf16_t*)(ws + WS_Q), (const bf16_t*)(ws + WS_K), (const bf16_t*)(ws + WS_V), (bf16_t*)(ws + WSB_OC + (size_t)(bh >> 2) * DLT_OC), a.in[2] + l * 256, a.in[3] + l * 128, l, (char*)lds + RING_OFF); }
         } else if (kind == PH_MIXB) {
             if (vcu < 256) fft::stage2_item(vcu >> 5, vcu & 31, (const bf16_t*)(ws + WS_XT), (bf16_t*)(ws + WSB_OC + (size_t)(vcu >> 5) * DLT_OC), ldsl + RING_OFF);
             if (vcu < 256) gla::gla_b_item(vcu >> 5, (vcu >> 3) & 3, vcu & 7, ws, a.in[7] + l * 64, (bf16_t*)(ws + WSB_OC + (size_t)(vcu >> 5) * DLT_OC), ldsl + RING_OFF);
@@ -1138,13 +1185,30 @@
             for (int j = 0; j < 4; ++j) { gg[j] = *((const f32x4*)g2 + lane + 64 * j); bq[j] = *((const f32x4*)b2v + lane + 64 * j); }
             const bool grp_rows = (G % 8 == 0) && (S % ((G / 8) * NWAVES) == 0);
             const int r_first = grp_rows ? (bx & 7) * S + (bx >> 3) * NWAVES + wave : vcu * NWAVES + wave, r_step = grp_rows ? (G / 8) * NWAVES : G * NWAVES, r_end = grp_rows ? (bx & 7) * S + S : T;
-            for (int row = r_first; row < r_end; row += r_step) { const RowStat rs = row_stat(ST2, row);
-                const u32x2* xr = (const u32x2*)(XB + (size_t)row * 1024) + lane; f32x4* yr = (f32x4*)(Y2 + (size_t)row * 1024) + lane;
-#pragma unroll
-                for (int j = 0; j < 4; ++j) { const u32x2 w = xr[64 * j]; const f32x4 v = {__uint_as_float(w.x << 16), __uint_as_float(w.x & 0xffff0000u), __uint_as_float(w.y << 16), __uint_as_float(w.y & 0xffff0000u)};
-                    yr[64 * j] = (v - rs.mu) * rs.rstd * gg[j] + bq[j]; } }
+            for (int row = r_first; row < r_end; row += 4 * r_step) { float sv[4]; u32x2 w[4][4];
+#pragma unroll
+                for (int q = 0; q < 4; ++q) { const int rq = (row + q * r_step < r_end) ? row + q * r_step : row;
+                    sv[q] = ST2[(size_t)rq * 32 + (lane & 31)];
+                    const u32x2* xr = (const u32x2*)(XB + (size_t)rq * 1024) + lane;
+#pragma unroll
+                    for (int j = 0; j < 4; ++j) w[q][j] = xr[64 * j]; }
+#pragma unroll
+                for (int q = 0; q < 4; ++q) { if (row + q * r_step < r_end) {
+                    float t = sv[q]; t = xadd<2>(t); t = xadd<4>(t); t = xadd<8>(t); t = xadd<16>(t);
+                    const float o = __int_as_float(__builtin_amdgcn_ds_swizzle(__float_as_int(t), (1 << 10) | 0x1f));
+                    const float s_ = (lane & 1) ? o : t, ss_ = (lane & 1) ? t : o;
+                    const float mu = s_ * (1.f / 1024.f), var = ss_ * (1.f / 1024.f) - mu * mu, rstd = rsqrtf(fmaxf(var, 0.f) + EPS);
+                    f32x4* yr = (f32x4*)(Y2 + (size_t)(row + q * r_step) * 1024) + lane;
+#pragma unroll
+                    for (int j = 0; j < 4; ++j) { const u32x2 ww = w[q][j]; const f32x4 v = {__uint_as_float(ww.x << 16), __uint_as_float(ww.x & 0xffff0000u), __uint_as_float(ww.y << 16), __uint_as_float(ww.y & 0xffff0000u)};
+                        yr[64 * j] = (v - mu) * rstd * gg[j] + bq[j]; } } } }
         }
-        if (ph + 1 < a.ph_hi) { const bool local = grp_ok && kind != PH_PRO; if (local) xcd_barrier(gbar); else xcd_barrier(bar); }
+        typedef unsigned rt_u32x4 __attribute__((ext_vector_type(4))); rt_u32x4 rt0 = {0u, 0u, 0u, 0u}, rt1 = rt0;
+        auto mid = [&]() { if (threadIdx.x >= 256) { const unsigned o_ = (unsigned)(((bx >> 3) * 256 + (threadIdx.x - 256)) * 16);
+                if (o_ < (unsigned)CODE_PREWARM_BYTES) rt0 = *(const volatile rt_u32x4*)(code0 + o_);
+                if (o_ + 131072u < (unsigned)CODE_PREWARM_BYTES) rt1 = *(const volatile rt_u32x4*)(code0 + o_ + 131072u); } };
+        if (ph + 1 < a.ph_hi) { const bool local = grp_ok && kind != PH_PRO; if (local && kind == PH_ATT) xcd_split_wait(gbar, (unsigned)(G / 8) * (unsigned)(l + 1), mid); else if (local) xcd_barrier(gbar, mid); else xcd_barrier(bar); }
+        asm volatile("" :: "v"(rt0), "v"(rt1));
     }
 }
 
```

Result: faster. 1.119 ms (-4.4%).
